# Kernel optimization log

Measured on AMD Instinct MI355X. Metric: run time of the kernel, lower is better.

Reference implementation:

```python
"""Hybrid autoregressive decoder trunk: DEPTH post-norm (DeepNorm) layers.
Each layer has two sub-layers, both modulated by the per-sequence conditioning
vector c through adaLN shift / scale / gate.
  1. Token mixing with parallel head groups. One combined input projection is
     split by columns into four head groups:
       gated short convolution | RWKV-7 time mixing |
       sliding-window GQA with attention sinks and T5 relative bias |
       S5 complex-diagonal state space.
     The four group outputs are concatenated and pass through one output projection.
  2. Hierarchical mixture of gated-MLP experts: top-1 expert group, then top-2
     experts within that group.
Residual update per sub-layer: x <- LayerNorm(ALPHA * x + (1 + gate(c)) * sublayer(x)).
Inputs:  x (BATCH, SEQ, D_MODEL) float32, c (BATCH, D_MODEL) float32, plus weights.
Output:  (BATCH, SEQ, D_MODEL).
"""
import math
import jax
import jax.numpy as jnp
from jax import lax
import numpy as np

D_MODEL = 2048
BATCH = 2
SEQ = 8192
DEPTH = 2

F32 = jnp.float32
HEAD_DIM = 64
GROUP_WIDTH = D_MODEL // 4
D_MIX = 4 * GROUP_WIDTH
CONV_WIDTH = 3
RWKV_HEADS = GROUP_WIDTH // HEAD_DIM
RWKV_DECAY_RANK = 96
RWKV_A_RANK = 96
RWKV_GATE_RANK = 128
RWKV_GN_EPS = 64e-5
ATT_HEADS = GROUP_WIDTH // HEAD_DIM
ATT_KV_HEADS = max(1, ATT_HEADS // 4)
WINDOW = 128
ATT_BLOCK = 128
N_BUCKETS = 32
NEG_INF = -1e30
S5_CH = 16
S5_GROUPS = GROUP_WIDTH // S5_CH
S5_STATE = 64
N_EXPERT_GROUPS = 4
EXPERTS_PER_GROUP = 8
N_EXPERTS = N_EXPERT_GROUPS * EXPERTS_PER_GROUP
TOP_K = 2
D_EXPERT = D_MODEL // 4
MOE_BLOCK = 128
ALPHA = (2 * DEPTH) ** 0.25
BETA = (8 * DEPTH) ** -0.25
LN_EPS = 1e-5
RW_OFF = 3 * GROUP_WIDTH
RW_COLS = 3 * GROUP_WIDTH + RWKV_DECAY_RANK + RWKV_A_RANK + RWKV_GATE_RANK
ATT_OFF = RW_OFF + RW_COLS
ATT_Q = ATT_HEADS * HEAD_DIM
ATT_KV = ATT_KV_HEADS * HEAD_DIM
S5_OFF = ATT_OFF + ATT_Q + 2 * ATT_KV
N_IN = S5_OFF + GROUP_WIDTH


def layer_norm(x, gain=None, bias=None, eps=LN_EPS):
    x32 = x.astype(F32)
    mean = jnp.mean(x32, axis=-1, keepdims=True)
    var = jnp.mean(jnp.square(x32 - mean), axis=-1, keepdims=True)
    y = (x32 - mean) * lax.rsqrt(var + eps)
    if gain is not None:
        y = y * gain.astype(F32) + bias.astype(F32)
    return y


def ada_input(x, shift, scale):
    return (layer_norm(x) * (1.0 + scale[:, None, :]) + shift[:, None, :]).astype(x.dtype)


def short_conv_mixer(b_gate, c_gate, h, conv_w):
    z = c_gate * h
    z = lax.conv_general_dilated(z, conv_w[:, None, :].astype(z.dtype), window_strides=(1,),
                                 padding=[(CONV_WIDTH - 1, 0)],
                                 dimension_numbers=('NWC', 'WIO', 'NWC'),
                                 feature_group_count=z.shape[-1])
    return b_gate * z


def wkv7_scan(r, decay, k, v, a_vec, b_vec):
    Bsz, _, H, N = r.shape

    def step(state, inp):
        r_t, w_t, k_t, v_t, a_t, b_t = inp
        sa = jnp.einsum('bhvk,bhk->bhv', state, a_t)
        state = (state * w_t[:, :, None, :] + v_t[..., :, None] * k_t[..., None, :]
                 + sa[..., :, None] * b_t[..., None, :])
        return state, jnp.einsum('bhvk,bhk->bhv', state, r_t)

    xs = tuple(jnp.swapaxes(t, 0, 1) for t in (r, decay, k, v, a_vec, b_vec))
    _, ys = lax.scan(step, jnp.zeros((Bsz, H, N, N), F32), xs)
    return jnp.swapaxes(ys, 0, 1)


def rwkv7_mixer(cols, mu, w0, w2, a0, a2, g2, k_k, k_a, r_k, gn_g, gn_b):
    Bsz, S, _ = cols.shape
    G = GROUP_WIDTH
    p = cols.astype(F32)
    p_prev = jnp.pad(p, ((0, 0), (1, 0), (0, 0)))[:, :-1]
    p = p + (p_prev - p) * mu.astype(F32)
    r, k, v = p[..., :G], p[..., G:2 * G], p[..., 2 * G:3 * G]
    o = 3 * G
    w_lo = p[..., o:o + RWKV_DECAY_RANK]
    o += RWKV_DECAY_RANK
    a_lo = p[..., o:o + RWKV_A_RANK]
    o += RWKV_A_RANK
    g_lo = p[..., o:o + RWKV_GATE_RANK]
    w = -jax.nn.softplus(-(w0 + jnp.tanh(w_lo) @ w2)) - 0.5
    decay = jnp.exp(-jnp.exp(w))
    a = jax.nn.sigmoid(a0 + a_lo @ a2)
    g = jax.nn.sigmoid(g_lo) @ g2

    def heads(t):
        return t.reshape(Bsz, S, RWKV_HEADS, HEAD_DIM)

    kk = heads(k * k_k)
    kk = kk / jnp.maximum(jnp.sqrt(jnp.sum(kk * kk, axis=-1, keepdims=True)), 1e-12)
    k = k * (1.0 + (a - 1.0) * k_a)
    rh, kh, vh = heads(r), heads(k), heads(v)
    y = wkv7_scan(rh, heads(decay), kh, vh, -kk, kk * heads(a))
    mean = jnp.mean(y, axis=-1, keepdims=True)
    var = jnp.mean(jnp.square(y - mean), axis=-1, keepdims=True)
    y = ((y - mean) * lax.rsqrt(var + RWKV_GN_EPS)).reshape(Bsz, S, G) * gn_g + gn_b
    bonus = jnp.sum(rh * kh * r_k, axis=-1, keepdims=True) * vh
    return (y + bonus.reshape(Bsz, S, G)) * g


def t5_bucket(rel):
    n = jnp.maximum(rel, 0)
    max_exact = N_BUCKETS // 2
    n_f = jnp.maximum(n, 1).astype(F32)
    large = max_exact + (jnp.log(n_f / max_exact) / math.log(WINDOW / max_exact)
                         * (N_BUCKETS - max_exact)).astype(jnp.int32)
    return jnp.where(n < max_exact, n, jnp.minimum(large, N_BUCKETS - 1))


def swa_sink_attention(q, k, v, sinks, rel_bias):
    Bsz, S, _ = q.shape
    nb = S // ATT_BLOCK
    rep = ATT_HEADS // ATT_KV_HEADS
    qb = q.astype(F32).reshape(Bsz, nb, ATT_BLOCK, ATT_KV_HEADS, rep, HEAD_DIM)

    def with_prev(t):
        t = t.astype(F32).reshape(Bsz, nb, ATT_BLOCK, ATT_KV_HEADS, HEAD_DIM)
        prev = jnp.concatenate([jnp.zeros_like(t[:, :1]), t[:, :-1]], axis=1)
        return jnp.concatenate([prev, t], axis=2)

    kw, vw = with_prev(k), with_prev(v)
    scores = jnp.einsum('bnqgrd,bnkgd->bngrqk', qb, kw) * (HEAD_DIM ** -0.5)
    qi = jnp.arange(ATT_BLOCK)[:, None]
    kj = jnp.arange(2 * ATT_BLOCK)[None, :]
    rel = qi + ATT_BLOCK - kj
    bias = rel_bias.astype(F32)[t5_bucket(rel)]
    bias = jnp.transpose(bias, (2, 0, 1)).reshape(ATT_KV_HEADS, rep, ATT_BLOCK, 2 * ATT_BLOCK)
    key_pos = jnp.arange(nb)[:, None] * ATT_BLOCK + kj - ATT_BLOCK
    valid = ((rel >= 0) & (rel < WINDOW))[None] & (key_pos >= 0)[:, None, :]
    scores = jnp.where(valid[None, :, None, None], scores + bias, NEG_INF)
    sink = jnp.broadcast_to(sinks.astype(F32).reshape(1, 1, ATT_KV_HEADS, rep, 1, 1),
                            scores.shape[:-1] + (1,))
    probs = jax.nn.softmax(jnp.concatenate([scores, sink], axis=-1), axis=-1)[..., :-1]
    out = jnp.einsum('bngrqk,bnkgd->bnqgrd', probs, vw)
    return out.reshape(Bsz, S, ATT_Q)


def s5_mixer(u, lam_re, lam_im, log_dt, b_re, b_im, c_re, c_im, d_skip, glu_w, glu_b):
    Bsz, S, _ = u.shape
    u32 = u.astype(F32).reshape(Bsz, S, S5_GROUPS, S5_CH)
    lr, li = lam_re.astype(F32), lam_im.astype(F32)
    delta = jnp.exp(log_dt.astype(F32))[:, None]
    mag = jnp.exp(lr * delta)
    ab_re, ab_im = mag * jnp.cos(li * delta), mag * jnp.sin(li * delta)
    den = lr * lr + li * li
    z_re = ((ab_re - 1.0) * lr + ab_im * li) / den
    z_im = (ab_im * lr - (ab_re - 1.0) * li) / den
    br, bi = b_re.astype(F32), b_im.astype(F32)
    bb_re = z_re[..., None] * br - z_im[..., None] * bi
    bb_im = z_re[..., None] * bi + z_im[..., None] * br
    bu_re = jnp.einsum('gpc,bsgc->bsgp', bb_re, u32)
    bu_im = jnp.einsum('gpc,bsgc->bsgp', bb_im, u32)
    a_re = jnp.broadcast_to(ab_re, (1, S) + ab_re.shape)
    a_im = jnp.broadcast_to(ab_im, (1, S) + ab_im.shape)

    def combine(e1, e2):
        a1r, a1i, b1r, b1i = e1
        a2r, a2i, b2r, b2i = e2
        return (a2r * a1r - a2i * a1i, a2r * a1i + a2i * a1r,
                a2r * b1r - a2i * b1i + b2r, a2r * b1i + a2i * b1r + b2i)

    _, _, xr, xi = lax.associative_scan(combine, (a_re, a_im, bu_re, bu_im), axis=1)
    y = (jnp.einsum('gcp,bsgp->bsgc', c_re.astype(F32), xr)
         - jnp.einsum('gcp,bsgp->bsgc', c_im.astype(F32), xi)
         + d_skip.astype(F32) * u32)
    y = jax.nn.gelu(y.reshape(Bsz, S, GROUP_WIDTH))
    return y * jax.nn.sigmoid(y @ glu_w.astype(F32) + glu_b.astype(F32))


def hierarchical_moe(h, wg, bg, we, be, w1, w3, w2):
    Bsz, S, D = h.shape
    T = Bsz * S
    ht = h.reshape(T, D)
    h32 = ht.astype(F32)
    g_probs = jax.nn.softmax(h32 @ wg.astype(F32) + bg.astype(F32), axis=-1)
    g_val, g_idx = lax.top_k(g_probs, 1)
    e_logits = (h32 @ we.astype(F32) + be.astype(F32)).reshape(T, N_EXPERT_GROUPS, EXPERTS_PER_GROUP)
    e_logits = jnp.take_along_axis(e_logits, g_idx[:, :, None], axis=1)[:, 0]
    e_val, e_idx = lax.top_k(e_logits, TOP_K)
    weights = jax.nn.softmax(e_val, axis=-1) * g_val
    expert_id = g_idx * EXPERTS_PER_GROUP + e_idx
    n_assign = T * TOP_K
    n_rows = ((n_assign + N_EXPERTS * (MOE_BLOCK - 1) + MOE_BLOCK - 1) // MOE_BLOCK) * MOE_BLOCK
    n_blocks = n_rows // MOE_BLOCK
    flat_e = expert_id.reshape(n_assign)
    flat_tok = jnp.repeat(jnp.arange(T, dtype=jnp.int32), TOP_K)
    order = jnp.argsort(flat_e)
    se, stok, sw = flat_e[order], flat_tok[order], weights.reshape(n_assign)[order]
    counts = jnp.bincount(flat_e, length=N_EXPERTS)
    padded = ((counts + MOE_BLOCK - 1) // MOE_BLOCK) * MOE_BLOCK
    pad_end = jnp.cumsum(padded)
    pad_start = pad_end - padded
    raw_start = jnp.cumsum(counts) - counts
    dest = pad_start[se] + (jnp.arange(n_assign) - raw_start[se])
    row_tok = jnp.zeros((n_rows,), jnp.int32).at[dest].set(stok)
    block_expert = jnp.minimum(
        jnp.searchsorted(pad_end, jnp.arange(n_blocks) * MOE_BLOCK, side='right'), N_EXPERTS - 1)
    xb = ht[row_tok].reshape(n_blocks, MOE_BLOCK, D)

    def expert_block(args):
        xblk, e = args
        return (jax.nn.silu(xblk @ w1[e]) * (xblk @ w3[e])) @ w2[e]

    yr = lax.map(expert_block, (xb, block_expert)).reshape(n_rows, D)
    ya = yr[dest].astype(F32) * sw[:, None]
    return jax.ops.segment_sum(ya, stok, num_segments=T).reshape(Bsz, S, D)


def setup_inputs(seed: int = 0) -> dict:
    key = jax.random.key(seed)
    keys = jax.random.split(key, 48)
    counter = [0]

    def nxt():
        k = keys[counter[0]]
        counter[0] += 1
        return k

    def nrm(shape, scale):
        return jax.random.normal(nxt(), shape, F32) * scale

    def unif(shape, lo, hi):
        return jax.random.uniform(nxt(), shape, F32, lo, hi)

    L, D, G = DEPTH, D_MODEL, GROUP_WIDTH
    col_scale = np.ones((N_IN,), np.float32)
    col_scale[RW_OFF + 2 * G:RW_OFF + 3 * G] = BETA
    col_scale[ATT_OFF + ATT_Q + ATT_KV:ATT_OFF + ATT_Q + 2 * ATT_KV] = BETA
    return {
        'x': nrm((BATCH, SEQ, D), 1.0),
        'c': nrm((BATCH, D), 1.0),
        'w_ada': nrm((L, D, 6 * D), 0.2 * D ** -0.5),
        'b_ada': nrm((L, 6 * D), 0.02),
        'ln_g': 1.0 + nrm((L, 2, D), 0.02),
        'ln_b': nrm((L, 2, D), 0.02),
        'w_in': nrm((L, D, N_IN), D ** -0.5) * jnp.asarray(col_scale),
        'w_out': nrm((L, D_MIX, D), BETA * D_MIX ** -0.5),
        'conv_w': nrm((L, CONV_WIDTH, G), CONV_WIDTH ** -0.5),
        'rwkv_mu': unif((L, RW_COLS), 0.0, 1.0),
        'rwkv_w0': jnp.linspace(-6.0, -1.0, G, dtype=F32)[None] + nrm((L, G), 0.1),
        'rwkv_w2': nrm((L, RWKV_DECAY_RANK, G), 0.1 * RWKV_DECAY_RANK ** -0.5),
        'rwkv_a0': nrm((L, G), 0.1),
        'rwkv_a2': nrm((L, RWKV_A_RANK, G), 0.5 * RWKV_A_RANK ** -0.5),
        'rwkv_g2': nrm((L, RWKV_GATE_RANK, G), RWKV_GATE_RANK ** -0.5),
        'rwkv_kk': 0.85 + nrm((L, G), 0.02),
        'rwkv_ka': 1.0 + nrm((L, G), 0.02),
        'rwkv_rk': -0.04 + nrm((L, RWKV_HEADS, HEAD_DIM), 0.02),
        'rwkv_gn_g': 1.0 + nrm((L, G), 0.02),
        'rwkv_gn_b': nrm((L, G), 0.02),
        'attn_sinks': nrm((L, ATT_HEADS), 0.5),
        'rel_bias': nrm((N_BUCKETS, ATT_HEADS), 0.5),
        's5_lambda_re': -0.5 + nrm((L, S5_GROUPS, S5_STATE), 0.01),
        's5_lambda_im': math.pi * jnp.arange(S5_STATE, dtype=F32)[None, None] + nrm((L, S5_GROUPS, S5_STATE), 0.01),
        's5_log_dt': unif((L, S5_GROUPS), math.log(1e-3), math.log(1e-1)),
        's5_b_re': nrm((L, S5_GROUPS, S5_STATE, S5_CH), (2 * S5_CH) ** -0.5),
        's5_b_im': nrm((L, S5_GROUPS, S5_STATE, S5_CH), (2 * S5_CH) ** -0.5),
        's5_c_re': nrm((L, S5_GROUPS, S5_CH, S5_STATE), S5_STATE ** -0.5),
        's5_c_im': nrm((L, S5_GROUPS, S5_CH, S5_STATE), S5_STATE ** -0.5),
        's5_d': nrm((L, S5_GROUPS, S5_CH), 0.5),
        's5_glu_w': nrm((L, G, G), G ** -0.5),
        's5_glu_b': nrm((L, G), 0.02),
        'router_group_w': nrm((L, D, N_EXPERT_GROUPS), D ** -0.5),
        'router_group_b': nrm((L, N_EXPERT_GROUPS), 0.01),
        'router_expert_w': nrm((L, D, N_EXPERTS), D ** -0.5),
        'router_expert_b': nrm((L, N_EXPERTS), 0.01),
        'moe_w1': nrm((L, N_EXPERTS, D, D_EXPERT), BETA * D ** -0.5),
        'moe_w3': nrm((L, N_EXPERTS, D, D_EXPERT), BETA * D ** -0.5),
        'moe_w2': nrm((L, N_EXPERTS, D_EXPERT, D), BETA * D_EXPERT ** -0.5),
    }


def reference(x, c, w_ada, b_ada, ln_g, ln_b, w_in, w_out, conv_w, rwkv_mu, rwkv_w0, rwkv_w2,
              rwkv_a0, rwkv_a2, rwkv_g2, rwkv_kk, rwkv_ka, rwkv_rk, rwkv_gn_g, rwkv_gn_b,
              attn_sinks, rel_bias, s5_lambda_re, s5_lambda_im, s5_log_dt, s5_b_re, s5_b_im,
              s5_c_re, s5_c_im, s5_d, s5_glu_w, s5_glu_b, router_group_w, router_group_b,
              router_expert_w, router_expert_b, moe_w1, moe_w3, moe_w2):
    dt = x.dtype
    G = GROUP_WIDTH
    for l in range(DEPTH):
        mod = (jax.nn.silu(c) @ w_ada[l] + b_ada[l]).astype(F32)
        sh1, sc1, gt1, sh2, sc2, gt2 = jnp.split(mod, 6, axis=-1)
        h = ada_input(x, sh1, sc1)
        p = h @ w_in[l]
        y_conv = short_conv_mixer(p[..., 0:G], p[..., G:2 * G], p[..., 2 * G:3 * G], conv_w[l])
        y_rwkv = rwkv7_mixer(p[..., RW_OFF:ATT_OFF], rwkv_mu[l], rwkv_w0[l], rwkv_w2[l],
                             rwkv_a0[l], rwkv_a2[l], rwkv_g2[l], rwkv_kk[l], rwkv_ka[l],
                             rwkv_rk[l], rwkv_gn_g[l], rwkv_gn_b[l])
        y_att = swa_sink_attention(p[..., ATT_OFF:ATT_OFF + ATT_Q],
                                   p[..., ATT_OFF + ATT_Q:ATT_OFF + ATT_Q + ATT_KV],
                                   p[..., ATT_OFF + ATT_Q + ATT_KV:S5_OFF],
                                   attn_sinks[l], rel_bias)
        y_ssm = s5_mixer(p[..., S5_OFF:N_IN], s5_lambda_re[l], s5_lambda_im[l], s5_log_dt[l],
                         s5_b_re[l], s5_b_im[l], s5_c_re[l], s5_c_im[l], s5_d[l],
                         s5_glu_w[l], s5_glu_b[l])
        y_mix = jnp.concatenate([t.astype(dt) for t in (y_conv, y_rwkv, y_att, y_ssm)], axis=-1) @ w_out[l]
        x = layer_norm(ALPHA * x.astype(F32) + (1.0 + gt1)[:, None, :] * y_mix.astype(F32),
                       ln_g[l, 0], ln_b[l, 0]).astype(dt)
        h = ada_input(x, sh2, sc2)
        y_moe = hierarchical_moe(h, router_group_w[l], router_group_b[l], router_expert_w[l],
                                 router_expert_b[l], moe_w1[l], moe_w3[l], moe_w2[l])
        x = layer_norm(ALPHA * x.astype(F32) + (1.0 + gt2)[:, None, :] * y_moe.astype(F32),
                       ln_g[l, 1], ln_b[l, 1]).astype(dt)
    return x
```

## Files before the change

### kernel.hip

```cpp
#include <hip/hip_runtime.h>
#include <cstdio>
#include <cstdint>
namespace pg8 {
#define PG8_LAS __attribute__((address_space(3)))
typedef unsigned short bf16_t;
typedef short bf16x8 __attribute__((ext_vector_type(8)));
typedef float f32x4 __attribute__((ext_vector_type(4)));
typedef unsigned u32x4 __attribute__((ext_vector_type(4)));
constexpr int BM = 256, BK = 64, HALF = 128, HTB = HALF * BK * 2  , STAGE_BYTES = 8 * HTB, NXCD = 8, WGM = 8;

__host__ __device__ __forceinline__ int lds_byte(int r, int c) { const int st = (r >> 4) * 2 + (c >> 5), rr = r & 15, cc = c & 31, ob = rr * 64 + cc * 2; return st * 1024 + (ob ^ (((ob >> 9) & 1) << 5)); }
__host__ __device__ __forceinline__ void stage_rc(int b, int& R, int& C) { const int st = b / 1024, sb = b % 1024, swz = sb ^ (((sb >> 9) & 1) << 5); R = (st >> 1) * 16 + swz / 64; C = (st & 1) * 32 + (swz % 64) / 2; }
__host__ __device__ __forceinline__ int perm32(int rho) { const int n = rho >> 4, i = rho & 15; return 8 * (i >> 2) + 4 * n + (i & 3); }


struct Unit { int pm, pn, po; };
struct Gemm { const bf16_t* A; const bf16_t* Bt; int K; };

struct StaticOrder {
    int nM, nN, nwg, G, c;
    __device__ void init(int M, int N, int G_, int c_) { nM = M / BM; nN = N / BM; nwg = nM * nN; G = G_; c = c_; }
    __device__ bool next(int i, Unit& u) const {
        const long L = (long)i * G + c; if (L >= nwg) return false;
        int wgid = (int)L; { const int q = nwg / NXCD, r = nwg % NXCD, xcd = wgid % NXCD, off = wgid / NXCD; wgid = (xcd < r ? xcd * (q + 1) : r * (q + 1) + (xcd - r) * q) + off; }
        const int nig = WGM * nN, gid = wgid / nig, fm = gid * WGM, gsz = (nM - fm) < WGM ? (nM - fm) : WGM;
        u.pm = fm + ((wgid % nig) % gsz); u.pn = (wgid % nig) / gsz; u.po = u.pn; return true;
    }
    __device__ __forceinline__ void a_ready(const Unit&) const {}
    __device__ __forceinline__ void done(const Unit&) const {}
};
struct GroupedOrder {
    int ntiles, npn, G, c; const int* tile_e;
    __device__ bool next(int i, Unit& u) const {
        const int L = i * G + c; if (L >= ntiles * npn) return false;
        const int t = L / npn, pn = L % npn; u.pm = t; u.po = pn; u.pn = tile_e[t] * npn + pn; return true;
    }
    __device__ __forceinline__ void a_ready(const Unit&) const {}
    __device__ __forceinline__ void done(const Unit&) const {}
};
__device__ __forceinline__ unsigned cvt_pk_bf16(float lo, float hi) { unsigned r; asm volatile("v_cvt_pk_bf16_f32 %0, %1, %2" : "=v"(r) : "v"(lo), "v"(hi)); return r; }
template <class Epi, class Sched, bool ALIGN_EPI = false, bool SP2 = false>
__device__ __forceinline__ void gemm_phase(PG8_LAS unsigned char* lds, const Gemm g, const Sched& S, const Epi& E) {
    int tid_ = threadIdx.x; asm volatile("" : "+v"(tid_));
    const int tid = tid_, wid = __builtin_amdgcn_readfirstlane(tid >> 6), lane = tid & 63, wr = wid >> 2, wc = wid & 3, fr = lane & 15, fq = lane >> 4;
    const int K = g.K, nt = K / BK;
    unsigned voffA[2], voffB[2];
#pragma unroll
    for (int i = 0; i < 2; ++i) { int R, C; stage_rc(tid * 16 + i * 8192, R, C); const int Rb = Epi::PERM ? ((R & ~31) + perm32(R & 31)) : R;
        voffA[i] = (unsigned)(R * K + C) * 2u; voffB[i] = (unsigned)(Rb * K + C) * 2u; }
    const size_t kstep = (size_t)(BK * 2);
    const size_t hstep = (size_t)HALF * K * 2;
    const size_t tstep = 2 * hstep;
    const unsigned ldsw = (unsigned)wid * 1024u;
    const int aoff = lds_byte(wr * 64 + fr, fq * 8), boff = lds_byte(wc * 32 + fr, fq * 8);
#define PG8_SA(b, h) (((b) * 2 + (h)) * HTB)
#define PG8_SB(b, h) ((4 + (b) * 2 + (h)) * HTB)
#define PG8_STAGE(bufoff, gbase, voff) do { _Pragma("unroll") for (int _i = 0; _i < 2; ++_i) \
        __builtin_amdgcn_global_load_lds((const unsigned*)((const char*)(gbase) + (voff)[_i]), (PG8_LAS unsigned*)(lds + (bufoff) + ldsw + _i * 8192), 16, 0, 0); } while (0)
#define PG8_LDA(dst, b, h) do { _Pragma("unroll") for (int m = 0; m < 4; ++m) _Pragma("unroll") for (int k = 0; k < 2; ++k) dst[m][k] = *(const PG8_LAS bf16x8*)(lds + PG8_SA(b, h) + aoff + m * 2048 + k * 1024); } while (0)
#define PG8_LDB(dst, b, h) do { _Pragma("unroll") for (int n = 0; n < 2; ++n) _Pragma("unroll") for (int k = 0; k < 2; ++k) dst[n][k] = *(const PG8_LAS bf16x8*)(lds + PG8_SB(b, h) + boff + n * 2048 + k * 1024); } while (0)
#define PG8_MMA(ai, bj, At, Bt) do { __builtin_amdgcn_s_setprio(1); _Pragma("unroll") for (int m = 0; m < 4; ++m) _Pragma("unroll") for (int n = 0; n < 2; ++n) _Pragma("unroll") for (int k = 0; k < 2; ++k) \
        acc[ai][bj][m][n] = __builtin_amdgcn_mfma_f32_16x16x32_bf16(Bt[n][k], At[m][k], acc[ai][bj][m][n], 0, 0, 0); __builtin_amdgcn_s_setprio(0); } while (0)
#define PG8_WAIT_V(n) asm volatile("s_waitcnt vmcnt(" #n ")" ::: "memory")
#define PG8_WAIT_L(n) asm volatile("s_waitcnt lgkmcnt(" #n ")" ::: "memory")
#define PG8_BAR __builtin_amdgcn_s_barrier()
#define PG8_SCHED __builtin_amdgcn_sched_barrier(0)
    Unit cur, nxt; int ui = 0;
    if (!S.next(0, cur)) return;
    f32x4 acc[2][2][4][2];
#pragma unroll
    for (int a = 0; a < 2; ++a)
#pragma unroll
        for (int b = 0; b < 2; ++b)
#pragma unroll
            for (int m = 0; m < 4; ++m)
#pragma unroll
                for (int n = 0; n < 2; ++n) acc[a][b][m][n] = (f32x4){0.f, 0.f, 0.f, 0.f};
    bf16x8 At[4][2], B0[2][2], B1[2][2];
    const char* cA = (const char*)g.A + (size_t)cur.pm * tstep; const char* cB = (const char*)g.Bt + (size_t)cur.pn * tstep;
    S.a_ready(cur);
    if constexpr (SP2) {
        PG8_STAGE(PG8_SB(0, 0), cB, voffB); PG8_STAGE(PG8_SB(0, 1), cB + hstep, voffB); PG8_STAGE(PG8_SA(0, 0), cA, voffA); PG8_STAGE(PG8_SA(0, 1), cA + hstep, voffA);
        if (wr == 1) PG8_BAR;
        PG8_WAIT_V(2); PG8_BAR;
        PG8_STAGE(PG8_SB(1, 0), cB + kstep, voffB); PG8_STAGE(PG8_SA(1, 0), cA + kstep, voffA); PG8_STAGE(PG8_SB(1, 1), cB + hstep + kstep, voffB);
        PG8_WAIT_V(6); PG8_BAR;
    } else {
        PG8_STAGE(PG8_SB(0, 0), cB, voffB); PG8_STAGE(PG8_SA(0, 0), cA, voffA); PG8_STAGE(PG8_SB(0, 1), cB + hstep, voffB); PG8_STAGE(PG8_SA(0, 1), cA + hstep, voffA);
        if (wr == 1) PG8_BAR;
        PG8_WAIT_V(4); PG8_BAR;
        PG8_STAGE(PG8_SB(1, 0), cB + kstep, voffB); PG8_STAGE(PG8_SA(1, 0), cA + kstep, voffA); PG8_STAGE(PG8_SB(1, 1), cB + hstep + kstep, voffB);
        PG8_WAIT_V(6); PG8_BAR;
    }
    for (;;) {
        const bool has_next = S.next(ui + 1, nxt);
        const char* nA = has_next ? (const char*)g.A + (size_t)nxt.pm * tstep : cA; const char* nB = has_next ? (const char*)g.Bt + (size_t)nxt.pn * tstep : cB;
        for (int t = 0; t < nt; t += 2) {
            const bool last = (t == nt - 2);
            const char* a1 = cA + (size_t)(t + 1) * kstep;
            const char* a2 = last ? nA : cA + (size_t)(t + 2) * kstep; const char* b2 = last ? nB : cB + (size_t)(t + 2) * kstep;
            const char* a3 = a2 + kstep; const char* b3 = b2 + kstep;
            if (last && has_next) S.a_ready(nxt);
            if constexpr (SP2) {
            PG8_LDB(B0, 0, 0); PG8_LDB(B1, 0, 1); PG8_SCHED; PG8_LDA(At, 0, 0); PG8_STAGE(PG8_SA(1, 1), a1 + hstep, voffA);
            PG8_WAIT_V(8); PG8_WAIT_L(0); PG8_BAR; PG8_MMA(0, 0, At, B0); PG8_MMA(0, 1, At, B1); PG8_BAR; PG8_SCHED;
            PG8_LDA(At, 0, 1); PG8_STAGE(PG8_SB(0, 0), b2, voffB); PG8_STAGE(PG8_SB(0, 1), b2 + hstep, voffB); PG8_STAGE(PG8_SA(0, 0), a2, voffA);
            PG8_WAIT_V(8); PG8_WAIT_L(0); PG8_BAR; PG8_MMA(1, 0, At, B0); PG8_MMA(1, 1, At, B1); PG8_BAR; PG8_SCHED;
            PG8_LDB(B0, 1, 0); PG8_LDB(B1, 1, 1); PG8_SCHED; PG8_LDA(At, 1, 0); PG8_STAGE(PG8_SA(0, 1), a2 + hstep, voffA);
            PG8_WAIT_V(8); PG8_WAIT_L(0); PG8_BAR; PG8_MMA(0, 0, At, B0); PG8_MMA(0, 1, At, B1); PG8_BAR; PG8_SCHED;
            PG8_LDA(At, 1, 1); PG8_STAGE(PG8_SB(1, 0), b3, voffB); PG8_STAGE(PG8_SB(1, 1), b3 + hstep, voffB); PG8_STAGE(PG8_SA(1, 0), a3, voffA);
            PG8_WAIT_V(8); PG8_WAIT_L(0); PG8_BAR; PG8_MMA(1, 0, At, B0); PG8_MMA(1, 1, At, B1); PG8_BAR; PG8_SCHED;
            } else {
            PG8_LDB(B0, 0, 0); PG8_SCHED; PG8_LDA(At, 0, 0); PG8_STAGE(PG8_SA(1, 1), a1 + hstep, voffA);
            PG8_WAIT_L(8); PG8_BAR; PG8_WAIT_L(0); PG8_MMA(0, 0, At, B0); PG8_BAR; PG8_SCHED;
            PG8_LDB(B1, 0, 1); PG8_STAGE(PG8_SB(0, 0), b2, voffB);
            PG8_BAR; PG8_WAIT_L(0); PG8_MMA(0, 1, At, B1); PG8_BAR;
            PG8_LDA(At, 0, 1); PG8_STAGE(PG8_SA(0, 0), a2, voffA);
            PG8_BAR; PG8_WAIT_L(0); PG8_MMA(1, 0, At, B0); PG8_BAR; PG8_SCHED;
            PG8_STAGE(PG8_SB(0, 1), b2 + hstep, voffB);
            PG8_WAIT_V(6); PG8_BAR; PG8_MMA(1, 1, At, B1); PG8_BAR;
            PG8_LDB(B0, 1, 0); PG8_SCHED; PG8_LDA(At, 1, 0); PG8_STAGE(PG8_SA(0, 1), a2 + hstep, voffA);
            PG8_WAIT_L(8); PG8_BAR; PG8_WAIT_L(0); PG8_MMA(0, 0, At, B0); PG8_BAR; PG8_SCHED;
            PG8_LDB(B1, 1, 1); PG8_STAGE(PG8_SB(1, 0), b3, voffB);
            PG8_BAR; PG8_WAIT_L(0); PG8_MMA(0, 1, At, B1); PG8_BAR;
            PG8_LDA(At, 1, 1); PG8_STAGE(PG8_SA(1, 0), a3, voffA);
            PG8_BAR; PG8_WAIT_L(0); PG8_MMA(1, 0, At, B0); PG8_BAR; PG8_SCHED;
            PG8_STAGE(PG8_SB(1, 1), b3 + hstep, voffB);
            PG8_WAIT_V(6); PG8_BAR; PG8_MMA(1, 1, At, B1); PG8_BAR;
            }
        }
        if constexpr (ALIGN_EPI) { if (wr == 0) PG8_BAR; }
        if constexpr (!Epi::AFTER_DRAIN) { E(acc, cur, wr, wc, fr, fq); S.done(cur); }
        if (!has_next) break;
#pragma unroll
        for (int a = 0; a < 2; ++a)
#pragma unroll
            for (int b = 0; b < 2; ++b)
#pragma unroll
                for (int m = 0; m < 4; ++m)
#pragma unroll
                    for (int n = 0; n < 2; ++n) acc[a][b][m][n] = (f32x4){0.f, 0.f, 0.f, 0.f};
        cur = nxt; cA = nA; cB = nB; ++ui;
        if constexpr (ALIGN_EPI) { if (wr == 1) PG8_BAR; }
    }
    PG8_WAIT_V(0);
    if constexpr (!ALIGN_EPI) { if (wr == 0) PG8_BAR; }
    PG8_BAR;
    if constexpr (Epi::AFTER_DRAIN) { E.fused(acc, cur, wr, wc, fr, fq, lds, wid, lane); S.done(cur); }
#undef PG8_SA
#undef PG8_SB
#undef PG8_STAGE
#undef PG8_LDA
#undef PG8_LDB
#undef PG8_MMA
#undef PG8_WAIT_V
#undef PG8_WAIT_L
#undef PG8_BAR
#undef PG8_SCHED
}
}

constexpr int D = 2048, BATCH = 2, SEQ = 8192, T = BATCH * SEQ, DEPTH = 2, GW = 512;
constexpr int RW_OFF = 3 * GW, RW_COLS = 3 * GW + 96 + 96 + 128, ATT_OFF = RW_OFF + RW_COLS, S5_OFF = ATT_OFF + 512 + 256, NIN = S5_OFF + GW, NINP = 4864;
static_assert(NIN == 4672 && ATT_OFF == 3392 && S5_OFF == 4160, "column layout");
constexpr int NEXP = 32, DEXP = 512, MAXTILES = 160, MAXROWS = MAXTILES * 256;
constexpr float ALPHA = 1.41421356237f, LN_EPS = 1e-5f, GN_EPS = 64e-5f;
constexpr int NWAVES = 8, NT = 512;
constexpr int KS_MOD = 8;

constexpr size_t MiB = 1u << 20;
constexpr size_t WS_CTL = 0, CTL_ZERO_BYTES = 1 * MiB;
constexpr size_t WS_MODP = 1 * MiB;
constexpr size_t WS_MODF = 4 * MiB;
constexpr size_t WS_WIN = 5 * MiB;
constexpr size_t WS_WOUT = 24 * MiB;
constexpr size_t WS_GLU = 32 * MiB;
constexpr size_t WS_LORA = WS_GLU + MiB / 2;
constexpr size_t WS_ROUT = 33 * MiB;
constexpr size_t WS_S5C = WS_ROUT + MiB / 2;
constexpr size_t WS_MISC = 34 * MiB;
constexpr size_t WS_W13 = 36 * MiB;
constexpr size_t WS_W2 = 164 * MiB;
constexpr size_t WS_H = 228 * MiB;
constexpr size_t WS_Z = 292 * MiB;
constexpr size_t WS_P = 420 * MiB;
constexpr size_t WS_YCAT = 572 * MiB;
constexpr size_t WS_RW = 636 * MiB;
constexpr size_t WS_RWSC = 892 * MiB;
constexpr size_t WS_YS = 894 * MiB;
constexpr size_t WS_S5E = 910 * MiB;
constexpr size_t WS_S5X = 914 * MiB;
constexpr size_t WS_WIN2 = 918 * MiB;
constexpr size_t WS_LORA2 = 937 * MiB, WS_S5C2 = 938 * MiB;
constexpr size_t WS_END = 939 * MiB;
constexpr size_t WS_XB = WS_P;
constexpr size_t WS_YR = WS_P;
constexpr size_t WS_HLO = WS_RW;
constexpr size_t WS_HMID = WS_RW + 64 * MiB;
static_assert(WS_P + (size_t)MAXROWS * 2048 * 2 <= WS_RW, "XB overlay");
constexpr size_t MI_COUNTS = 0;
constexpr size_t MI_TILEE = 64 * 1024;
constexpr size_t MI_ROUTE_E = 128 * 1024;
constexpr size_t MI_ROUTE_W = 256 * 1024;
constexpr size_t MI_DEST = 384 * 1024;
constexpr size_t MI_ROWW = 512 * 1024;
constexpr size_t S5C_LAM = 0;
constexpr size_t S5C_BB = 32 * 1024;
constexpr size_t S5C_CP = 32 * 1024 + 256 * 1024;
static_assert(S5C_CP + 32 * 16 * 128 * 2 <= MiB / 2, "S5C");
__device__ __forceinline__ constexpr size_t ws_win(int l) { return (l & 1) ? WS_WIN2 : WS_WIN; }
__device__ __forceinline__ constexpr size_t ws_lora(int l) { return (l & 1) ? WS_LORA2 : WS_LORA; }
__device__ __forceinline__ constexpr size_t ws_s5c(int l) { return (l & 1) ? WS_S5C2 : WS_S5C; }
constexpr int CW_BAR = 4096;

constexpr int RING_OFF = 0, RING_BYTES = 131072;
constexpr int XTRA_OFF = RING_BYTES;
constexpr int LDSCTL_OFF = XTRA_OFF + 16384, MISC_OFF = LDSCTL_OFF + 320;
constexpr int LDS_BYTES = LDSCTL_OFF + 1024;
static_assert(LDS_BYTES <= 163840, "LDS");

#define GAS __attribute__((address_space(1)))
#define LAS __attribute__((address_space(3)))
#define DI __device__ __forceinline__
typedef unsigned short bf16;
typedef unsigned v4u __attribute__((ext_vector_type(4)));
typedef unsigned v2u __attribute__((ext_vector_type(2)));
typedef float f32x4 __attribute__((ext_vector_type(4)));
typedef float f32x2 __attribute__((ext_vector_type(2)));
typedef int i32x2 __attribute__((ext_vector_type(2)));
typedef short bf16x8 __attribute__((ext_vector_type(8)));
typedef GAS unsigned gu32;
#define RLX_AGENT __ATOMIC_RELAXED, __HIP_MEMORY_SCOPE_AGENT
#define LDS_WAIT() asm volatile("s_waitcnt lgkmcnt(0)" ::: "memory")
#define VM_WAIT() asm volatile("s_waitcnt vmcnt(0)" ::: "memory")
using pg8::cvt_pk_bf16;
DI float bf_lo(unsigned u) { return __builtin_bit_cast(float, u << 16); }
DI float bf_hi(unsigned u) { return __builtin_bit_cast(float, u & 0xffff0000u); }
DI float bf1(bf16 b) { return __builtin_bit_cast(float, (unsigned)b << 16); }
DI float sigmoidf_(float x) { return 1.f / (1.f + __expf(-x)); }
DI float siluf_(float x) { return x / (1.f + __expf(-x)); }
DI float tanhf_(float x) { const float e = __expf(-2.f * fabsf(x)); const float t = (1.f - e) / (1.f + e); return x < 0.f ? -t : t; }
DI float gelu_tanh(float x) { const float u = 0.7978845608028654f * (x + 0.044715f * x * x * x); return 0.5f * x * (1.f + tanhf_(u)); }
DI float wave_sum(float v) {
#pragma unroll
    for (int o = 1; o < 64; o <<= 1) v += __shfl_xor(v, o);
    return v;
}
DI bf16x8 as_frag(v4u v) { return __builtin_bit_cast(bf16x8, v); }
#define MFMA16(a, b, c) __builtin_amdgcn_mfma_f32_16x16x32_bf16((a), (b), (c), 0, 0, 0)

#define XB_TMO      128
#define XB_XCNT(j)  (256  + 64 * (j))
#define XB_XSUB(j)  (1280 + 64 * (j))
#define XB_XGEN(j)  (2304 + 64 * (j))
#define XB_TOP      3328
#define XB_TOPGEN   3392
#define XCD_BAR_WORDS 3456
#define XB_SPIN_CAP (1u << 18)
__device__ __forceinline__ unsigned xb_ld(unsigned* p)              { return __hip_atomic_load(p, __ATOMIC_RELAXED, __HIP_MEMORY_SCOPE_AGENT); }
__device__ __forceinline__ unsigned xb_add(unsigned* p, unsigned v) { return __hip_atomic_fetch_add(p, v, __ATOMIC_RELAXED, __HIP_MEMORY_SCOPE_AGENT); }
__device__ __forceinline__ unsigned xb_xcc_id() { return (unsigned)__builtin_amdgcn_s_getreg((3 << 11) | 20) & 0xFu; }
#define XB_SPIN(cond, bar) do { unsigned _sp = 0; while (cond) { __builtin_amdgcn_s_sleep(1); \
    if ((++_sp & 255u) == 0u) { if (xb_ld(&(bar)[XB_TMO])) break; if (_sp > XB_SPIN_CAP) { atomicAdd(&(bar)[XB_TMO], 1u); break; } } } } while (0)
struct XcdBarrier { unsigned* bar; unsigned x; volatile LAS unsigned* st; };
__device__ __forceinline__ XcdBarrier xcd_barrier_post(unsigned* bar, volatile LAS unsigned* st) {
    XcdBarrier b; b.bar = bar; b.x = xb_xcc_id(); b.st = st;
    if (threadIdx.x == 0) (void)xb_add(&bar[XB_XCNT(b.x)], 1u);
    return b;
}
__device__ __forceinline__ void xcd_barrier_complete(unsigned* bar, unsigned x, unsigned& nloc, unsigned& nx) {
    const unsigned G = gridDim.x * gridDim.y * gridDim.z;
    unsigned sum, cnt, mine, sp = 0u;
    for (;;) {
        sum = 0u; cnt = 0u; mine = 0u;
#pragma unroll
        for (unsigned j = 0; j < 16; ++j) { const unsigned c = xb_ld(&bar[XB_XCNT(j)]); sum += c; cnt += (c > 0u) ? 1u : 0u; mine = (j == x) ? c : mine; }
        if (sum == G) break;
        __builtin_amdgcn_s_sleep(1);
        if ((++sp & 255u) == 0u) { if (xb_ld(&bar[XB_TMO])) break; if (sp > XB_SPIN_CAP) { atomicAdd(&bar[XB_TMO], 1u); break; } }
    }
    nloc = mine > 0u ? mine : 1u; nx = cnt > 0u ? cnt : 1u;
}
__device__ __forceinline__ void xcd_barrier(const XcdBarrier& b) {
    asm volatile("s_waitcnt vmcnt(0)" ::: "memory");
    __syncthreads();
    if (threadIdx.x == 0) {
        unsigned* bar = b.bar;
        __builtin_amdgcn_s_waitcnt(0);
        unsigned nloc = b.st[0], nx = b.st[1];
        if (nloc == 0u) { xcd_barrier_complete(bar, b.x, nloc, nx); b.st[0] = nloc; b.st[1] = nx; }
        const unsigned old = xb_add(&bar[XB_XSUB(b.x)], 1u);
        const unsigned gen = old / nloc;
        if (old + 1u == (gen + 1u) * nloc) {
            __builtin_amdgcn_fence(__ATOMIC_RELEASE, "agent");
            asm volatile("s_waitcnt vmcnt(0)" ::: "memory");
            const unsigned og = xb_add(&bar[XB_TOP], 1u);
            const unsigned tg = og / nx;
            if (og + 1u == (tg + 1u) * nx) xb_add(&bar[XB_TOPGEN], 1u);
            else XB_SPIN(xb_ld(&bar[XB_TOPGEN]) == tg, bar);
            __builtin_amdgcn_fence(__ATOMIC_ACQUIRE, "agent");
            xb_add(&bar[XB_XGEN(b.x)], 1u);
            asm volatile("s_waitcnt vmcnt(0)" ::: "memory");
        } else {
            XB_SPIN(xb_ld(&bar[XB_XGEN(b.x)]) == gen, bar);
            __builtin_amdgcn_fence(__ATOMIC_ACQUIRE, "agent");
            asm volatile("s_waitcnt vmcnt(0)" ::: "memory");
        }
    }
    __syncthreads();
}

struct Frame {
    LAS unsigned char* lds;
    int tid, lane, wave, G, blk;
};
struct Args { const float* in[39]; float* out; unsigned char* ws; int ph_lo, ph_hi; };
typedef const __attribute__((address_space(4))) Args* KArgs;
DI KArgs launder(KArgs p) { asm volatile("" : "+s"(p)); return p; }
enum { I_X = 0, I_C, I_WADA, I_BADA, I_LNG, I_LNB, I_WIN, I_WOUT, I_CONVW, I_MU, I_W0, I_W2, I_A0, I_A2, I_G2, I_KK, I_KA, I_RK, I_GNG, I_GNB,
       I_SINKS, I_RELB, I_LRE, I_LIM, I_LOGDT, I_BRE, I_BIM, I_CRE, I_CIM, I_S5D, I_GLUW, I_GLUB, I_RGW, I_RGB, I_REW, I_REB, I_MW1, I_MW3, I_MW2 };

DI Frame mkframe(LAS unsigned char* lds) {
    Frame F; int t = threadIdx.x; asm volatile("" : "+v"(t)); int g = gridDim.x, b = blockIdx.x; asm volatile("" : "+s"(g), "+s"(b));
    F.lds = lds; F.tid = t; F.lane = t & 63; F.wave = __builtin_amdgcn_readfirstlane(t >> 6); F.G = g; F.blk = b; return F;
}
DI float mod_val(KArgs A, int l, int b, int col) {
    const float* mp = (const float*)(A->ws + WS_MODP) + ((size_t)(l * KS_MOD) * 2 + b) * 12288 + col;
    float s = A->in[I_BADA][l * 12288 + col];
#pragma unroll
    for (int ks = 0; ks < KS_MOD; ++ks) s += mp[(size_t)ks * 2 * 12288];
    return s;
}
template <bool PARTIAL = false>
DI void stage_mod(KArgs A, LAS float* dst, int l, int which, float add, int tid) {
    const float* mf = (const float*)(A->ws + WS_MODF) + (size_t)l * 2 * 12288 + which * 2048;
    for (int i = tid; i < 2 * 2048; i += NT) { const int b = i >> 11, c = i & 2047; dst[i] = add + (PARTIAL ? mod_val(A, l, b, which * 2048 + c) : mf[b * 12288 + c]); }
}
DI void mod_finalize(KArgs A, const Frame& F, int l) {
    float* mf = (float*)(A->ws + WS_MODF) + (size_t)l * 2 * 12288;
    for (int i = F.blk * NT + F.tid; i < 2 * 12288; i += F.G * NT) { const int b = i / 12288, c = i % 12288; mf[i] = mod_val(A, l, b, c); }
}
constexpr int TSCR = 64 * 65 * 4;
DI void transpose_item(const float* W, int K, int N, bf16* WT, int k0, int n0, int drow0, LAS float* scr, int lane) {
    f32x4 r[16]; const int rs = lane >> 4, cj = 4 * (lane & 15);
#pragma unroll
    for (int i = 0; i < 16; ++i) r[i] = *(const GAS f32x4*)(W + (size_t)(k0 + 4 * i + rs) * N + n0 + cj);
#pragma unroll
    for (int i = 0; i < 16; ++i) { LAS float* d = scr + (4 * i + rs) * 65 + cj; d[0] = r[i].x; d[1] = r[i].y; d[2] = r[i].z; d[3] = r[i].w; }
    LDS_WAIT(); asm volatile("" ::: "memory");
    const int c = lane & 7;
#pragma unroll
    for (int j = 0; j < 8; ++j) { const int n = (lane >> 3) + 8 * j; const LAS float* q = scr + (8 * c) * 65 + n;
        v4u o; o.x = cvt_pk_bf16(q[0 * 65], q[1 * 65]); o.y = cvt_pk_bf16(q[2 * 65], q[3 * 65]); o.z = cvt_pk_bf16(q[4 * 65], q[5 * 65]); o.w = cvt_pk_bf16(q[6 * 65], q[7 * 65]);
        *(GAS v4u*)(WT + (size_t)(drow0 + n) * K + k0 + 8 * c) = o; }
    LDS_WAIT(); asm volatile("" ::: "memory");
}
DI void phase_wprep_a(KArgs A, const Frame& F, int l, int wid, int nw) {
    LAS float* scr = (LAS float*)(F.lds + RING_OFF + F.wave * TSCR);
    const int gw = wid, NGW = nw;
    { const float* W = A->in[I_WIN] + (size_t)l * D * NIN; bf16* WT = (bf16*)(A->ws + ws_win(l));
      constexpr int NB = NIN / 64, ITEMS = (D / 64) * NB;
      for (int it = gw; it < ITEMS; it += NGW) { const int kb = it / NB, nb = it % NB; transpose_item(W, D, NIN, WT, 64 * kb, 64 * nb, 64 * nb, scr, F.lane); }
      for (int i = gw * 64 + F.lane; i < (NINP - NIN) * D / 8; i += NGW * 64) *(GAS v4u*)(WT + (size_t)NIN * D + (size_t)i * 8) = (v4u){0u, 0u, 0u, 0u};
    }
    const int gt = wid * 64 + F.lane, NGT = nw * 64;
    { bf16* L0 = (bf16*)(A->ws + ws_lora(l)); bf16* L1 = L0 + 512 * 96; bf16* L2 = L1 + 512 * 96;
      const float* w2 = A->in[I_W2] + (size_t)l * 96 * 512; const float* a2 = A->in[I_A2] + (size_t)l * 96 * 512; const float* g2 = A->in[I_G2] + (size_t)l * 128 * 512;
      for (int i = gt; i < 512 * 96; i += NGT) { const int n = i / 96, k = i % 96; L0[i] = (bf16)(cvt_pk_bf16(w2[k * 512 + n], 0.f) & 0xffffu); L1[i] = (bf16)(cvt_pk_bf16(a2[k * 512 + n], 0.f) & 0xffffu); }
      for (int i = gt; i < 512 * 128; i += NGT) { const int n = i / 128, k = i % 128; L2[i] = (bf16)(cvt_pk_bf16(g2[k * 512 + n], 0.f) & 0xffffu); }
    }
    { unsigned char* sc = A->ws + ws_s5c(l);
      for (int i = gt; i < 32 * 64; i += NGT) { const int g = i >> 6;
          const float lr = A->in[I_LRE][l * 2048 + i], li = A->in[I_LIM][l * 2048 + i], dt = expf(A->in[I_LOGDT][l * 32 + g]);
          const float mag = expf(lr * dt), ar = mag * cosf(li * dt), ai = mag * sinf(li * dt);
          float pr = ar, pi = ai;
#pragma unroll
          for (int s = 0; s < 6; ++s) { const float nr = pr * pr - pi * pi, ni = 2.f * pr * pi; pr = nr; pi = ni; }
          ((f32x4*)(sc + S5C_LAM))[i] = (f32x4){ar, ai, pr, pi};
          const float den = lr * lr + li * li, zr = ((ar - 1.f) * lr + ai * li) / den, zi = (ai * lr - (ar - 1.f) * li) / den;
          float* bb = (float*)(sc + S5C_BB) + (size_t)i * 32;
          const float* br = A->in[I_BRE] + ((size_t)l * 2048 + i) * 16; const float* bi = A->in[I_BIM] + ((size_t)l * 2048 + i) * 16;
#pragma unroll
          for (int c = 0; c < 16; ++c) { bb[c] = zr * br[c] - zi * bi[c]; bb[16 + c] = zr * bi[c] + zi * br[c]; } }
      bf16* cp = (bf16*)(sc + S5C_CP);
      for (int i = gt; i < 32 * 16 * 128; i += NGT) { const int k = i & 127, gc = i >> 7, p = k >> 1;
          const float v = (k & 1) ? -A->in[I_CIM][((size_t)l * 512 + gc) * 64 + p] : A->in[I_CRE][((size_t)l * 512 + gc) * 64 + p];
          cp[i] = (bf16)(cvt_pk_bf16(v, 0.f) & 0xffffu); }
    }
    {
        constexpr int NCG = 12288 / 256, ITEMS = NCG * KS_MOD, ROWS = D / KS_MOD;
        for (int it = gw; it < ITEMS; it += NGW) {
            const int ll = l, r = it, cg = r / KS_MOD, ks = r % KS_MOD, col = cg * 256 + 4 * F.lane;
            const float* wp = A->in[I_WADA] + ((size_t)ll * D + ks * ROWS) * 12288 + col; const float* cv = A->in[I_C] + ks * ROWS;
            f32x4 a0 = {0.f, 0.f, 0.f, 0.f}, a1 = {0.f, 0.f, 0.f, 0.f};
#pragma unroll 8
            for (int k = 0; k < ROWS; ++k) { const f32x4 w = *(const GAS f32x4*)(wp + (size_t)k * 12288); const float s0 = siluf_(cv[k]), s1 = siluf_(cv[D + k]); a0 += w * s0; a1 += w * s1; }
            float* mp = (float*)(A->ws + WS_MODP) + ((size_t)(ll * KS_MOD + ks) * 2) * 12288 + col;
            *(GAS f32x4*)mp = a0; *(GAS f32x4*)(mp + 12288) = a1;
        }
    }
}
DI void phase_wprep_b(KArgs A, const Frame& F, int l, int wv0, int nwv) {
    LAS float* scr = (LAS float*)(F.lds + RING_OFF + F.wave * TSCR);
    const int gw = F.blk * NWAVES + F.wave - wv0, NGW = nwv;
    if (gw < 0) return;
    constexpr int IT_O = (D / 64) * (D / 64), IT_G = (512 / 64) * (512 / 64), IT_13 = (D / 64) * (DEXP / 64), IT_2 = (DEXP / 64) * (D / 64);
    constexpr int TOTAL = IT_O + IT_G + NEXP * (2 * IT_13 + IT_2);
    for (int it = gw; it < TOTAL; it += NGW) {
        int r = it;
        if (r < IT_O) { const int nbk = D / 64, kb = r / nbk, nb = r % nbk; transpose_item(A->in[I_WOUT] + (size_t)l * D * D, D, D, (bf16*)(A->ws + WS_WOUT), 64 * kb, 64 * nb, 64 * nb, scr, F.lane); continue; } r -= IT_O;
        if (r < IT_G) { const int nbk = 512 / 64, kb = r / nbk, nb = r % nbk; transpose_item(A->in[I_GLUW] + (size_t)l * 512 * 512, 512, 512, (bf16*)(A->ws + WS_GLU), 64 * kb, 64 * nb, 64 * nb, scr, F.lane); continue; } r -= IT_G;
        const int e = r / (2 * IT_13 + IT_2); r %= (2 * IT_13 + IT_2);
        if (r < 2 * IT_13) { const int which = r / IT_13, rr = r % IT_13, nbk = DEXP / 64, kb = rr / nbk, nb = rr % nbk, n0 = 64 * nb;
            const float* W = A->in[which ? I_MW3 : I_MW1] + ((size_t)l * NEXP + e) * D * DEXP;
            const int drow0 = e * 1024 + (n0 >> 7) * 256 + which * 128 + (n0 & 127);
            transpose_item(W, D, DEXP, (bf16*)(A->ws + WS_W13), 64 * kb, n0, drow0, scr, F.lane); continue; }
        r -= 2 * IT_13;
        { const int nbk = D / 64, kb = r / nbk, nb = r % nbk; const float* W = A->in[I_MW2] + ((size_t)l * NEXP + e) * DEXP * D;
          transpose_item(W, DEXP, D, (bf16*)(A->ws + WS_W2), 64 * kb, 64 * nb, e * 2048 + 64 * nb, scr, F.lane); }
    }
    { bf16* hi = (bf16*)(A->ws + WS_ROUT); bf16* lo = hi + 48 * 2048;
      for (int i = gw * 64 + F.lane; i < 48 * 2048; i += NGW * 64) { const int j = i >> 11, k = i & 2047;
          float w = 0.f; if (j < 4) w = A->in[I_RGW][((size_t)l * D + k) * 4 + j]; else if (j < 36) w = A->in[I_REW][((size_t)l * D + k) * 32 + (j - 4)];
          const unsigned h = cvt_pk_bf16(w, 0.f) & 0xffffu; const float wl = w - bf_lo(h);
          hi[i] = (bf16)h; lo[i] = (bf16)(cvt_pk_bf16(wl, 0.f) & 0xffffu); } }
}

DI void row_stats(const f32x4 (&v)[8], float& mean, float& rstd) {
    float s = 0.f;
#pragma unroll
    for (int j = 0; j < 8; ++j) s += (v[j].x + v[j].y) + (v[j].z + v[j].w);
    mean = wave_sum(s) * (1.f / D); float s2 = 0.f;
#pragma unroll
    for (int j = 0; j < 8; ++j) { const f32x4 d = v[j] - mean; s2 += (d.x * d.x + d.y * d.y) + (d.z * d.z + d.w * d.w); }
    rstd = 1.f / sqrtf(wave_sum(s2) * (1.f / D) + LN_EPS);
}
DI void ada_store(const f32x4 (&v)[8], const LAS float* sc1p, const LAS float* sh, bf16* hrow, bf16* lorow, int lane) {
    float mean, rstd; row_stats(v, mean, rstd);
#pragma unroll
    for (int j = 0; j < 8; ++j) { const int c = 4 * (lane + 64 * j);
        const f32x4 a = *(const LAS f32x4*)(sc1p + c), b = *(const LAS f32x4*)(sh + c);
        const f32x4 h = (v[j] - mean) * rstd * a + b;
        v2u o; o.x = cvt_pk_bf16(h.x, h.y); o.y = cvt_pk_bf16(h.z, h.w);
        *(GAS v2u*)(hrow + c) = o;
        if (lorow) { v2u q; q.x = cvt_pk_bf16(h.x - bf_lo(o.x), h.y - bf_hi(o.x)); q.y = cvt_pk_bf16(h.z - bf_lo(o.y), h.w - bf_hi(o.y)); *(GAS v2u*)(lorow + c) = q; } }
}
DI void phase_ln_in(KArgs A, const Frame& F, int l) {
    LAS float* ms = (LAS float*)(F.lds + RING_OFF);
    stage_mod<true>(A, ms + 4096, l, 0, 0.f, F.tid); stage_mod<true>(A, ms, l, 1, 1.f, F.tid);
    mod_finalize(A, F, l);
    __syncthreads();
    const int gw = F.blk * NWAVES + F.wave, NGW = F.G * NWAVES;
    const float* x = A->in[I_X]; bf16* H = (bf16*)(A->ws + WS_H);
    for (int row = gw; row < T; row += NGW) { const int b = row >> 13;
        const GAS f32x4* xr = (const GAS f32x4*)(x + (size_t)row * D) + F.lane; f32x4 v[8];
#pragma unroll
        for (int j = 0; j < 8; ++j) v[j] = xr[64 * j];
        ada_store(v, ms + b * 2048, ms + 4096 + b * 2048, H + (size_t)row * D, nullptr, F.lane); }
    __syncthreads();
}

struct EpiP {
    static constexpr bool PERM = true, AFTER_DRAIN = false;
    bf16* O; int ldc;
    DI void operator()(const f32x4 (&acc)[2][2][4][2], const pg8::Unit& u, int wr, int wc, int fr, int fq) const {
        const int row0 = u.pm * 256 + wr * 64 + fr, col0 = u.po * 256 + wc * 32 + 8 * fq;
#pragma unroll
        for (int ai = 0; ai < 2; ++ai)
#pragma unroll
            for (int m = 0; m < 4; ++m) { bf16* rowp = O + (size_t)(row0 + ai * 128 + m * 16) * ldc + col0;
#pragma unroll
                for (int bj = 0; bj < 2; ++bj) { const f32x4 v0 = acc[ai][bj][m][0], v1 = acc[ai][bj][m][1];
                    v4u w; w.x = cvt_pk_bf16(v0[0], v0[1]); w.y = cvt_pk_bf16(v0[2], v0[3]); w.z = cvt_pk_bf16(v1[0], v1[1]); w.w = cvt_pk_bf16(v1[2], v1[3]);
                    *(GAS v4u*)(rowp + bj * 128) = w; } }
    }
};
struct EpiGlu {
    static constexpr bool PERM = true, AFTER_DRAIN = false;
    const bf16* YS; bf16* O; const float* bias;
    DI void operator()(const f32x4 (&acc)[2][2][4][2], const pg8::Unit& u, int wr, int wc, int fr, int fq) const {
        const int row0 = u.pm * 256 + wr * 64 + fr, col0 = u.po * 256 + wc * 32 + 8 * fq;
#pragma unroll
        for (int ai = 0; ai < 2; ++ai)
#pragma unroll
            for (int m = 0; m < 4; ++m) { const int row = row0 + ai * 128 + m * 16;
#pragma unroll
                for (int bj = 0; bj < 2; ++bj) { const int col = col0 + bj * 128;
                    const v4u y = *(const GAS v4u*)(YS + (size_t)row * 512 + col);
                    const f32x4 b0 = *(const GAS f32x4*)(bias + col), b1 = *(const GAS f32x4*)(bias + col + 4);
                    const f32x4 v0 = acc[ai][bj][m][0] + b0, v1 = acc[ai][bj][m][1] + b1;
                    v4u w;
                    w.x = cvt_pk_bf16(bf_lo(y.x) * sigmoidf_(v0[0]), bf_hi(y.x) * sigmoidf_(v0[1]));
                    w.y = cvt_pk_bf16(bf_lo(y.y) * sigmoidf_(v0[2]), bf_hi(y.y) * sigmoidf_(v0[3]));
                    w.z = cvt_pk_bf16(bf_lo(y.z) * sigmoidf_(v1[0]), bf_hi(y.z) * sigmoidf_(v1[1]));
                    w.w = cvt_pk_bf16(bf_lo(y.w) * sigmoidf_(v1[2]), bf_hi(y.w) * sigmoidf_(v1[3]));
                    *(GAS v4u*)(O + (size_t)row * D + 1536 + col) = w; } }
    }
};
struct EpiZ {
    static constexpr bool PERM = false, AFTER_DRAIN = false;
    const float* X; float* Z; const LAS float* g1p;
    DI void operator()(const f32x4 (&acc)[2][2][4][2], const pg8::Unit& u, int wr, int wc, int fr, int fq) const {
        const int row0 = u.pm * 256 + wr * 64 + fr, col0 = u.po * 256 + wc * 32 + 4 * fq; const int b = (u.pm * 256) >> 13;
        f32x4 gv[2][2];
#pragma unroll
        for (int bj = 0; bj < 2; ++bj)
#pragma unroll
            for (int n = 0; n < 2; ++n) gv[bj][n] = *(const LAS f32x4*)(g1p + b * 2048 + col0 + bj * 128 + n * 16);
#pragma unroll
        for (int ai = 0; ai < 2; ++ai)
#pragma unroll
            for (int m = 0; m < 4; ++m) { const size_t ro = (size_t)(row0 + ai * 128 + m * 16) * D + col0;
#pragma unroll
                for (int bj = 0; bj < 2; ++bj)
#pragma unroll
                    for (int n = 0; n < 2; ++n) { const f32x4 xv = *(const GAS f32x4*)(X + ro + bj * 128 + n * 16);
                        *(GAS f32x4*)(Z + ro + bj * 128 + n * 16) = xv * ALPHA + gv[bj][n] * acc[ai][bj][m][n]; } }
    }
};
struct EpiMoeA {
    static constexpr bool PERM = true, AFTER_DRAIN = false;
    bf16* O;
    DI void operator()(const f32x4 (&acc)[2][2][4][2], const pg8::Unit& u, int wr, int wc, int fr, int fq) const {
        const int row0 = u.pm * 256 + wr * 64 + fr, col0 = u.po * 128 + wc * 32 + 8 * fq;
#pragma unroll
        for (int ai = 0; ai < 2; ++ai)
#pragma unroll
            for (int m = 0; m < 4; ++m) { const f32x4 a0 = acc[ai][0][m][0], a1 = acc[ai][0][m][1], b0 = acc[ai][1][m][0], b1 = acc[ai][1][m][1];
                v4u w; w.x = cvt_pk_bf16(siluf_(a0[0]) * b0[0], siluf_(a0[1]) * b0[1]); w.y = cvt_pk_bf16(siluf_(a0[2]) * b0[2], siluf_(a0[3]) * b0[3]);
                w.z = cvt_pk_bf16(siluf_(a1[0]) * b1[0], siluf_(a1[1]) * b1[1]); w.w = cvt_pk_bf16(siluf_(a1[2]) * b1[2], siluf_(a1[3]) * b1[3]);
                *(GAS v4u*)(O + (size_t)(row0 + ai * 128 + m * 16) * DEXP + col0) = w; }
    }
};
struct EpiMoeB {
    static constexpr bool PERM = true, AFTER_DRAIN = false;
    bf16* O; const float* roww;
    DI void operator()(const f32x4 (&acc)[2][2][4][2], const pg8::Unit& u, int wr, int wc, int fr, int fq) const {
        const int row0 = u.pm * 256 + wr * 64 + fr, col0 = u.po * 256 + wc * 32 + 8 * fq;
#pragma unroll
        for (int ai = 0; ai < 2; ++ai)
#pragma unroll
            for (int m = 0; m < 4; ++m) { const int row = row0 + ai * 128 + m * 16; const float s = roww[row]; bf16* rowp = O + (size_t)row * D + col0;
#pragma unroll
                for (int bj = 0; bj < 2; ++bj) { const f32x4 v0 = acc[ai][bj][m][0] * s, v1 = acc[ai][bj][m][1] * s;
                    v4u w; w.x = cvt_pk_bf16(v0[0], v0[1]); w.y = cvt_pk_bf16(v0[2], v0[3]); w.z = cvt_pk_bf16(v1[0], v1[1]); w.w = cvt_pk_bf16(v1[2], v1[3]);
                    *(GAS v4u*)(rowp + bj * 128) = w; } }
    }
};

DI void conv_part(KArgs A, const Frame& F, int l, int blk0, int nblk) {
    const bf16* P = (const bf16*)(A->ws + WS_P); bf16* Y = (bf16*)(A->ws + WS_YCAT); const float* cw = A->in[I_CONVW] + (size_t)l * 3 * GW;
    for (int i = (F.blk - blk0) * NT + F.tid; i < T * 64; i += nblk * NT) { const int t = i >> 6, c = (i & 63) * 8, ts = t & (SEQ - 1);
        const bf16* pr = P + (size_t)t * NINP + c;
        const v4u bg = *(const GAS v4u*)pr, c0 = *(const GAS v4u*)(pr + 512), h0 = *(const GAS v4u*)(pr + 1024);
        v4u c1 = {0u, 0u, 0u, 0u}, h1 = c1, c2 = c1, h2 = c1;
        if (ts >= 1) { c1 = *(const GAS v4u*)(pr - NINP + 512); h1 = *(const GAS v4u*)(pr - NINP + 1024); }
        if (ts >= 2) { c2 = *(const GAS v4u*)(pr - 2 * NINP + 512); h2 = *(const GAS v4u*)(pr - 2 * NINP + 1024); }
        const unsigned bgv[4] = {bg.x, bg.y, bg.z, bg.w}, c0v[4] = {c0.x, c0.y, c0.z, c0.w}, h0v[4] = {h0.x, h0.y, h0.z, h0.w}, c1v[4] = {c1.x, c1.y, c1.z, c1.w},
                       h1v[4] = {h1.x, h1.y, h1.z, h1.w}, c2v[4] = {c2.x, c2.y, c2.z, c2.w}, h2v[4] = {h2.x, h2.y, h2.z, h2.w};
        unsigned o[4];
#pragma unroll
        for (int k = 0; k < 4; ++k) {
            const float w0a = cw[c + 2 * k], w1a = cw[GW + c + 2 * k], w2a = cw[2 * GW + c + 2 * k], w0b = cw[c + 2 * k + 1], w1b = cw[GW + c + 2 * k + 1], w2b = cw[2 * GW + c + 2 * k + 1];
            const float ya = bf_lo(bgv[k]) * (w0a * bf_lo(c2v[k]) * bf_lo(h2v[k]) + w1a * bf_lo(c1v[k]) * bf_lo(h1v[k]) + w2a * bf_lo(c0v[k]) * bf_lo(h0v[k]));
            const float yb = bf_hi(bgv[k]) * (w0b * bf_hi(c2v[k]) * bf_hi(h2v[k]) + w1b * bf_hi(c1v[k]) * bf_hi(h1v[k]) + w2b * bf_hi(c0v[k]) * bf_hi(h0v[k]));
            o[k] = cvt_pk_bf16(ya, yb); }
        *(GAS v4u*)(Y + (size_t)t * D + c) = (v4u){o[0], o[1], o[2], o[3]}; }
}

constexpr int AK_PITCH = 144, AV_PITCH = 528;
constexpr int ATT_K_OFF = 0, ATT_V_OFF = 256 * AK_PITCH, ATT_B_OFF = ATT_V_OFF + 64 * AV_PITCH;
DI void attn_part(KArgs A, const Frame& F, int l, int blk0, int nblk, int item0, int item1) {
    const bf16* P = (const bf16*)(A->ws + WS_P); bf16* Y = (bf16*)(A->ws + WS_YCAT);
    LAS unsigned char* Ks = F.lds + RING_OFF + ATT_K_OFF; LAS unsigned char* Vs = F.lds + RING_OFF + ATT_V_OFF; LAS float* Bs = (LAS float*)(F.lds + RING_OFF + ATT_B_OFF);
    const int lane = F.lane, fr = lane & 15, fq = lane >> 4, w = F.wave;
    for (int item = item0 + (F.blk - blk0); item < item1; item += nblk) {
        const int b = item >> 7, g = (item >> 6) & 1, n = item & 63;
        const int tok0 = b * SEQ + 128 * (n - 1);
        for (int id = F.tid; id < 2048; id += NT) { const int key = id & 255, part = id >> 8; const bool ok = (n > 0) || (key >= 128);
            v4u kv = {0u, 0u, 0u, 0u}, vv = {0u, 0u, 0u, 0u};
            if (ok) { const bf16* src = P + (size_t)(tok0 + key) * NINP + ATT_OFF + 512 + 64 * g + 8 * part; kv = *(const GAS v4u*)src; vv = *(const GAS v4u*)(src + 128); }
            *(LAS v4u*)(Ks + key * AK_PITCH + 16 * part) = kv;
            LAS bf16* vd = (LAS bf16*)(Vs + (8 * part) * AV_PITCH) + key;
            vd[0 * (AV_PITCH / 2)] = (bf16)(vv.x & 0xffffu); vd[1 * (AV_PITCH / 2)] = (bf16)(vv.x >> 16); vd[2 * (AV_PITCH / 2)] = (bf16)(vv.y & 0xffffu); vd[3 * (AV_PITCH / 2)] = (bf16)(vv.y >> 16);
            vd[4 * (AV_PITCH / 2)] = (bf16)(vv.z & 0xffffu); vd[5 * (AV_PITCH / 2)] = (bf16)(vv.z >> 16); vd[6 * (AV_PITCH / 2)] = (bf16)(vv.w & 0xffffu); vd[7 * (AV_PITCH / 2)] = (bf16)(vv.w >> 16); }
        { const int r = F.tid >> 7, rel = F.tid & 127;
          int bucket = rel; if (rel >= 16) { bucket = 16 + (int)(logf((float)rel * (1.f / 16.f)) / logf(8.f) * 16.f); bucket = bucket < 31 ? bucket : 31; }
          Bs[r * 128 + rel] = A->in[I_RELB][bucket * 8 + 4 * g + r]; }
        __syncthreads();
        const int qi = 16 * w + fr, qtok = b * SEQ + 128 * n + qi;
#pragma unroll 1
        for (int r = 0; r < 4; ++r) { const int h = 4 * g + r;
            const bf16* qp = P + (size_t)qtok * NINP + ATT_OFF + 64 * h + 8 * fq;
            const bf16x8 q0 = as_frag(*(const GAS v4u*)qp), q1 = as_frag(*(const GAS v4u*)(qp + 32));
            const float sink = A->in[I_SINKS][l * 8 + h];
            f32x4 s[9]; float mx = sink;
#pragma unroll
            for (int kt = 0; kt < 9; ++kt) { const int nt = w + kt;
                const LAS unsigned char* kp = Ks + (16 * nt + fr) * AK_PITCH + 16 * fq;
                f32x4 acc = {0.f, 0.f, 0.f, 0.f};
                acc = MFMA16(as_frag(*(const LAS v4u*)kp), q0, acc); acc = MFMA16(as_frag(*(const LAS v4u*)(kp + 64)), q1, acc);
#pragma unroll
                for (int i = 0; i < 4; ++i) { const int j = 16 * nt + 4 * fq + i, rel = qi + 128 - j; const bool ok = (rel >= 0) && (rel < 128) && ((n > 0) || (j >= 128));
                    const float sc = ok ? acc[i] * 0.125f + Bs[r * 128 + (rel & 127)] : -1e30f; acc[i] = sc; mx = fmaxf(mx, sc); }
                s[kt] = acc; }
            mx = fmaxf(mx, __shfl_xor(mx, 16)); mx = fmaxf(mx, __shfl_xor(mx, 32));
            float den = 0.f;
#pragma unroll
            for (int kt = 0; kt < 9; ++kt)
#pragma unroll
                for (int i = 0; i < 4; ++i) { const float p = s[kt][i] > -1e29f ? __expf(s[kt][i] - mx) : 0.f; s[kt][i] = p; den += p; }
            den += __shfl_xor(den, 16); den += __shfl_xor(den, 32); den += __expf(sink - mx);
            const float inv = 1.f / den;
            f32x4 o[4];
#pragma unroll
            for (int dt = 0; dt < 4; ++dt) o[dt] = (f32x4){0.f, 0.f, 0.f, 0.f};
#pragma unroll
            for (int sp = 0; sp < 5; ++sp) { const int k0 = 2 * sp, k1 = 2 * sp + 1;
                v4u pf; pf.x = cvt_pk_bf16(s[k0][0], s[k0][1]); pf.y = cvt_pk_bf16(s[k0][2], s[k0][3]);
                if (k1 < 9) { pf.z = cvt_pk_bf16(s[k1 < 9 ? k1 : 8][0], s[k1 < 9 ? k1 : 8][1]); pf.w = cvt_pk_bf16(s[k1 < 9 ? k1 : 8][2], s[k1 < 9 ? k1 : 8][3]); } else { pf.z = 0u; pf.w = 0u; }
                int t0 = w + k0, t1 = w + k1; t1 = t1 < 16 ? t1 : 15;
#pragma unroll
                for (int dt = 0; dt < 4; ++dt) { const LAS unsigned char* vp = Vs + (16 * dt + fr) * AV_PITCH + 8 * fq;
                    const v2u va = *(const LAS v2u*)(vp + 32 * t0), vb = *(const LAS v2u*)(vp + 32 * t1);
                    o[dt] = MFMA16(as_frag((v4u){va.x, va.y, vb.x, vb.y}), as_frag(pf), o[dt]); } }
            bf16* op = Y + (size_t)qtok * D + 1024 + 64 * h + 4 * fq;
#pragma unroll
            for (int dt = 0; dt < 4; ++dt) { v2u ov; ov.x = cvt_pk_bf16(o[dt][0] * inv, o[dt][1] * inv); ov.y = cvt_pk_bf16(o[dt][2] * inv, o[dt][3] * inv); *(GAS v2u*)(op + 16 * dt) = ov; }
        }
        __syncthreads();
    }
}

DI void lerp8(const bf16* cur, const bf16* prv, bool has_prev, const float* mu, float (&o)[8]) {
    const v4u a = *(const GAS v4u*)cur; v4u b = {0u, 0u, 0u, 0u}; if (has_prev) b = *(const GAS v4u*)prv;
    const f32x4 m0 = *(const GAS f32x4*)mu, m1 = *(const GAS f32x4*)(mu + 4);
    const float av[8] = {bf_lo(a.x), bf_hi(a.x), bf_lo(a.y), bf_hi(a.y), bf_lo(a.z), bf_hi(a.z), bf_lo(a.w), bf_hi(a.w)};
    const float bv[8] = {bf_lo(b.x), bf_hi(b.x), bf_lo(b.y), bf_hi(b.y), bf_lo(b.z), bf_hi(b.z), bf_lo(b.w), bf_hi(b.w)};
    const float mv[8] = {m0.x, m0.y, m0.z, m0.w, m1.x, m1.y, m1.z, m1.w};
#pragma unroll
    for (int i = 0; i < 8; ++i) o[i] = av[i] + (bv[i] - av[i]) * mv[i];
}
DI void lerp4(const bf16* cur, const bf16* prv, bool has_prev, const float* mu, float (&o)[4]) {
    const v2u a = *(const GAS v2u*)cur; v2u b = {0u, 0u}; if (has_prev) b = *(const GAS v2u*)prv;
    const f32x4 m0 = *(const GAS f32x4*)mu;
    o[0] = bf_lo(a.x) + (bf_lo(b.x) - bf_lo(a.x)) * m0.x; o[1] = bf_hi(a.x) + (bf_hi(b.x) - bf_hi(a.x)) * m0.y;
    o[2] = bf_lo(a.y) + (bf_lo(b.y) - bf_lo(a.y)) * m0.z; o[3] = bf_hi(a.y) + (bf_hi(b.y) - bf_hi(a.y)) * m0.w;
}
constexpr size_t RWB = (size_t)T * GW;
DI void rwkv_prep_part(KArgs A, const Frame& F, int l, int blk0, int nblk) {
    const bf16* P = (const bf16*)(A->ws + WS_P); float* RW = (float*)(A->ws + WS_RW); f32x4* SC = (f32x4*)(A->ws + WS_RWSC);
    const bf16* L0 = (const bf16*)(A->ws + ws_lora(l)); const bf16* L1 = L0 + 512 * 96; const bf16* L2 = L1 + 512 * 96;
    const float* mu = A->in[I_MU] + (size_t)l * RW_COLS;
    const int lane = F.lane, fr = lane & 15, fq = lane >> 4;
    const int gw = (F.blk - blk0) * NWAVES + F.wave, NGW = nblk * NWAVES;
    for (int item = gw; item < (T / 16) * 8; item += NGW) {
        const int tg = item >> 3, h = item & 7, t = tg * 16 + fr; const bool hp = (t & (SEQ - 1)) != 0;
        const bf16* pc = P + (size_t)t * NINP + RW_OFF; const bf16* pp = pc - NINP;
        bf16x8 fw[3], fa[3], fg[4];
#pragma unroll
        for (int s = 0; s < 3; ++s) { float v[8]; const int c = 1536 + 32 * s + 8 * fq; lerp8(pc + c, pp + c, hp, mu + c, v);
            v4u o; o.x = cvt_pk_bf16(tanhf_(v[0]), tanhf_(v[1])); o.y = cvt_pk_bf16(tanhf_(v[2]), tanhf_(v[3])); o.z = cvt_pk_bf16(tanhf_(v[4]), tanhf_(v[5])); o.w = cvt_pk_bf16(tanhf_(v[6]), tanhf_(v[7])); fw[s] = as_frag(o); }
#pragma unroll
        for (int s = 0; s < 3; ++s) { float v[8]; const int c = 1632 + 32 * s + 8 * fq; lerp8(pc + c, pp + c, hp, mu + c, v);
            v4u o; o.x = cvt_pk_bf16(v[0], v[1]); o.y = cvt_pk_bf16(v[2], v[3]); o.z = cvt_pk_bf16(v[4], v[5]); o.w = cvt_pk_bf16(v[6], v[7]); fa[s] = as_frag(o); }
#pragma unroll
        for (int s = 0; s < 4; ++s) { float v[8]; const int c = 1728 + 32 * s + 8 * fq; lerp8(pc + c, pp + c, hp, mu + c, v);
            v4u o; o.x = cvt_pk_bf16(sigmoidf_(v[0]), sigmoidf_(v[1])); o.y = cvt_pk_bf16(sigmoidf_(v[2]), sigmoidf_(v[3])); o.z = cvt_pk_bf16(sigmoidf_(v[4]), sigmoidf_(v[5])); o.w = cvt_pk_bf16(sigmoidf_(v[6]), sigmoidf_(v[7])); fg[s] = as_frag(o); }
        float ss = 0.f;
#pragma unroll
        for (int nt = 0; nt < 4; ++nt) { const int c = 64 * h + 16 * nt + 4 * fq; float k4[4]; lerp4(pc + 512 + c, pp + 512 + c, hp, mu + 512 + c, k4);
            const f32x4 kkw = *(const GAS f32x4*)(A->in[I_KK] + l * GW + c);
#pragma unroll
            for (int i = 0; i < 4; ++i) { const float kq = k4[i] * kkw[i]; ss += kq * kq; } }
        ss += __shfl_xor(ss, 16); ss += __shfl_xor(ss, 32);
        const float inv = 1.f / fmaxf(sqrtf(ss), 1e-12f);
        float br = 0.f, kr = 0.f, rkr = 0.f;
#pragma unroll 1
        for (int nt = 0; nt < 4; ++nt) { const int cb = 64 * h + 16 * nt, nrow = cb + fr;
            f32x4 aw = {0.f, 0.f, 0.f, 0.f}, ac = aw, ag = aw;
#pragma unroll
            for (int s = 0; s < 3; ++s) { aw = MFMA16(as_frag(*(const GAS v4u*)(L0 + nrow * 96 + 32 * s + 8 * fq)), fw[s], aw); ac = MFMA16(as_frag(*(const GAS v4u*)(L1 + nrow * 96 + 32 * s + 8 * fq)), fa[s], ac); }
#pragma unroll
            for (int s = 0; s < 4; ++s) ag = MFMA16(as_frag(*(const GAS v4u*)(L2 + nrow * 128 + 32 * s + 8 * fq)), fg[s], ag);
            const int c = cb + 4 * fq;
            float r4[4], k4[4], v4[4]; lerp4(pc + c, pp + c, hp, mu + c, r4); lerp4(pc + 512 + c, pp + 512 + c, hp, mu + 512 + c, k4); lerp4(pc + 1024 + c, pp + 1024 + c, hp, mu + 1024 + c, v4);
            const f32x4 w0 = *(const GAS f32x4*)(A->in[I_W0] + l * GW + c), a0 = *(const GAS f32x4*)(A->in[I_A0] + l * GW + c), kkw = *(const GAS f32x4*)(A->in[I_KK] + l * GW + c), kaw = *(const GAS f32x4*)(A->in[I_KA] + l * GW + c),
                        rkw = *(const GAS f32x4*)(A->in[I_RK] + l * GW + c);
            f32x4 o_wr, o_kp, o_de, o_v, o_g, o_al, o_be;
#pragma unroll
            for (int i = 0; i < 4; ++i) {
                const float x = -(w0[i] + aw[i]);
                const float sp = (x > 20.f) ? x : log1pf(__expf(x));
                const float wv = -sp - 0.5f, de = __expf(-__expf(wv));
                const float a = sigmoidf_(a0[i] + ac[i]);
                const float kn = k4[i] * kkw[i] * inv, be = kn * a;
                const float kpv = k4[i] * (1.f + (a - 1.f) * kaw[i]);
                o_al[i] = -kn; o_be[i] = be; o_de[i] = de; o_wr[i] = de * r4[i]; o_kp[i] = kpv; o_v[i] = v4[i]; o_g[i] = ag[i];
                br += be * r4[i]; kr += kpv * r4[i]; rkr += r4[i] * kpv * rkw[i]; }
            const size_t o = (size_t)t * GW + c;
            *(GAS f32x4*)(RW + 0 * RWB + o) = o_al; *(GAS f32x4*)(RW + 1 * RWB + o) = o_de; *(GAS f32x4*)(RW + 2 * RWB + o) = o_wr; *(GAS f32x4*)(RW + 3 * RWB + o) = o_kp;
            *(GAS f32x4*)(RW + 4 * RWB + o) = o_be; *(GAS f32x4*)(RW + 5 * RWB + o) = o_v; *(GAS f32x4*)(RW + 6 * RWB + o) = o_g; }
        br += __shfl_xor(br, 16); br += __shfl_xor(br, 32); kr += __shfl_xor(kr, 16); kr += __shfl_xor(kr, 32); rkr += __shfl_xor(rkr, 16); rkr += __shfl_xor(rkr, 32);
        if (fq == 0) SC[(size_t)t * 8 + h] = (f32x4){br, kr, rkr, 0.f};
    }
}

template <bool FINAL>
DI void s5_pass(KArgs A, const Frame& F, int l, int blk0, int nblk) {
    const bf16* P = (const bf16*)(A->ws + WS_P); const unsigned char* sc = A->ws + ws_s5c(l);
    f32x2* E = (f32x2*)(A->ws + WS_S5E); const f32x2* X0 = (const f32x2*)(A->ws + WS_S5X); bf16* YS = (bf16*)(A->ws + WS_YS);
    const int lane = F.lane, fr = lane & 15, fq = lane >> 4;
    const int gw = (F.blk - blk0) * NWAVES + F.wave, NGW = nblk * NWAVES;
    constexpr int XP = 272;
    LAS unsigned char* xs = F.lds + RING_OFF + F.wave * (32 * XP);
    for (int item = gw; item < BATCH * 32 * 128; item += NGW) {
        const int b = item >> 12, g = (item >> 7) & 31, ch = item & 127, t0 = b * SEQ + 64 * ch;
        const f32x4 lam = ((const f32x4*)(sc + S5C_LAM))[g * 64 + lane];
        float bre[16], bim[16];
        { const f32x4* bp = (const f32x4*)((const float*)(sc + S5C_BB) + (size_t)(g * 64 + lane) * 32);
#pragma unroll
          for (int q = 0; q < 4; ++q) { const f32x4 a = bp[q], c = bp[4 + q]; bre[4 * q] = a.x; bre[4 * q + 1] = a.y; bre[4 * q + 2] = a.z; bre[4 * q + 3] = a.w; bim[4 * q] = c.x; bim[4 * q + 1] = c.y; bim[4 * q + 2] = c.z; bim[4 * q + 3] = c.w; } }
        const bf16* up = P + (size_t)(t0 + lane) * NINP + S5_OFF + 16 * g;
        const v4u u0 = *(const GAS v4u*)up, u1 = *(const GAS v4u*)(up + 8);
        const unsigned uw[8] = {u0.x, u0.y, u0.z, u0.w, u1.x, u1.y, u1.z, u1.w};
        float xr = 0.f, xi = 0.f;
        if (FINAL) { const f32x2 x0 = X0[(size_t)item * 64 + lane]; xr = x0.x; xi = x0.y; }
        bf16x8 cf[4];
        if (FINAL) {
#pragma unroll
            for (int s = 0; s < 4; ++s) cf[s] = as_frag(*(const GAS v4u*)((const bf16*)(sc + S5C_CP) + (size_t)(g * 16 + fr) * 128 + 32 * s + 8 * fq)); }
#pragma unroll 1
        for (int half = 0; half < 2; ++half) {
#pragma unroll 4
            for (int tt = 0; tt < 32; ++tt) { const int tl = half * 32 + tt;
                float br_ = 0.f, bi_ = 0.f;
#pragma unroll
                for (int k = 0; k < 8; ++k) { const unsigned uu = (unsigned)__builtin_amdgcn_readlane((int)uw[k], tl);
                    const float ua = bf_lo(uu), ub = bf_hi(uu);
                    br_ += bre[2 * k] * ua + bre[2 * k + 1] * ub; bi_ += bim[2 * k] * ua + bim[2 * k + 1] * ub; }
                const float nr = lam.x * xr - lam.y * xi + br_, ni = lam.x * xi + lam.y * xr + bi_; xr = nr; xi = ni;
                if (FINAL) *(LAS unsigned*)(xs + tt * XP + 4 * lane) = cvt_pk_bf16(xr, xi); }
            if (FINAL) {
                LDS_WAIT();
#pragma unroll
                for (int mt = 0; mt < 2; ++mt) { f32x4 acc = {0.f, 0.f, 0.f, 0.f};
#pragma unroll
                    for (int s = 0; s < 4; ++s) acc = MFMA16(cf[s], as_frag(*(const LAS v4u*)(xs + (16 * mt + fr) * XP + 64 * s + 16 * fq)), acc);
                    const int t = t0 + half * 32 + 16 * mt + fr, c = 16 * g + 4 * fq;
                    const v2u uq = *(const GAS v2u*)(P + (size_t)t * NINP + S5_OFF + c); const f32x4 dk = *(const GAS f32x4*)(A->in[I_S5D] + l * GW + c);
                    const float y0 = gelu_tanh(acc[0] + dk.x * bf_lo(uq.x)), y1 = gelu_tanh(acc[1] + dk.y * bf_hi(uq.x)), y2 = gelu_tanh(acc[2] + dk.z * bf_lo(uq.y)), y3 = gelu_tanh(acc[3] + dk.w * bf_hi(uq.y));
                    v2u o; o.x = cvt_pk_bf16(y0, y1); o.y = cvt_pk_bf16(y2, y3); *(GAS v2u*)(YS + (size_t)t * GW + c) = o; }
                LDS_WAIT();
            }
        }
        if (!FINAL) E[(size_t)item * 64 + lane] = (f32x2){xr, xi};
    }
}
DI void s5_carry(KArgs A, const Frame& F, int l, int blk0) {
    const int i = (F.blk - blk0) * NT + F.tid; if (i < 0 || i >= BATCH * 32 * 64) return;
    const int bg = i >> 6, p = i & 63, g = bg & 31;
    const f32x4 lam = ((const f32x4*)(A->ws + ws_s5c(l) + S5C_LAM))[g * 64 + p];
    const f32x2* E = (const f32x2*)(A->ws + WS_S5E) + (size_t)bg * 128 * 64 + p; f32x2* X0 = (f32x2*)(A->ws + WS_S5X) + (size_t)bg * 128 * 64 + p;
    float xr = 0.f, xi = 0.f;
#pragma unroll 1
    for (int c0 = 0; c0 < 128; c0 += 8) { f32x2 e[8];
#pragma unroll
        for (int k = 0; k < 8; ++k) e[k] = E[(size_t)(c0 + k) * 64];
#pragma unroll
        for (int k = 0; k < 8; ++k) { X0[(size_t)(c0 + k) * 64] = (f32x2){xr, xi}; const float nr = lam.z * xr - lam.w * xi + e[k].x, ni = lam.z * xi + lam.w * xr + e[k].y; xr = nr; xi = ni; } }
}

template <int CTRL> DI float dppf(float x) { return __builtin_bit_cast(float, __builtin_amdgcn_update_dpp(0, __builtin_bit_cast(int, x), CTRL, 0xF, 0xF, true)); }
DI float allsum16(float x) { x += dppf<0xB1>(x); x += dppf<0x4E>(x); x += dppf<0x141>(x); x += dppf<0x140>(x); return x; }
constexpr int SCH = 32;
constexpr int SB_VEC = 5 * SCH * 64 * 4, SB_V = SCH * 16 * 4, SB_SC = SCH * 8, SB_BYTES = SB_VEC + SB_V + SB_SC;
DI void rwkv_scan(KArgs A, const Frame& F) {
    const int bh = F.blk >> 2, q = F.blk & 3, b = bh >> 3, h = bh & 7;
    const float* RW = (const float*)(A->ws + WS_RW); const f32x4* SC = (const f32x4*)(A->ws + WS_RWSC); float* Yo = (float*)(A->ws + WS_RW) + 7 * RWB;
    const int lane = F.lane, w = F.wave;
    const bool loader = (w >= 4); const int lt = F.tid - 256;
    const int rho = lane >> 4, kq = lane & 15;
    f32x2 sa = {0.f, 0.f}, sb = {0.f, 0.f};
    constexpr int NCH = SEQ / SCH;
#define SCAN_LOAD(c_) do { const size_t tb_ = (size_t)b * SEQ + (size_t)(c_) * SCH; \
        _Pragma("unroll") for (int i = 0; i < 10; ++i) { const int idx = lt + 256 * i, arr = idx >> 9, rem = idx & 511, row = rem >> 4, c4 = rem & 15; \
            rv[i] = *(const GAS f32x4*)(RW + (size_t)arr * RWB + (tb_ + row) * GW + 64 * h + 4 * c4); } \
        if (lt < 128) { const int row = lt >> 2, c4 = lt & 3; rvv = *(const GAS f32x4*)(RW + 5 * RWB + (tb_ + row) * GW + 64 * h + 16 * q + 4 * c4); } \
        else if (lt < 128 + SCH) { rsc = SC[(tb_ + (lt - 128)) * 8 + h]; } } while (0)
#define SCAN_STORE(buf_) do { LAS unsigned char* base_ = F.lds + RING_OFF + (buf_) * SB_BYTES; \
        _Pragma("unroll") for (int i = 0; i < 10; ++i) { const int idx = lt + 256 * i; *(LAS f32x4*)(base_ + idx * 16) = rv[i]; } \
        if (lt < 128) *(LAS f32x4*)(base_ + SB_VEC + lt * 16) = rvv; \
        else if (lt < 128 + SCH) *(LAS f32x2*)(base_ + SB_VEC + SB_V + (lt - 128) * 8) = (f32x2){rsc.x, rsc.y}; } while (0)
#define SCAN_LD(P_, t_) do { const LAS unsigned char* p_ = base + (t_) * 256 + 16 * kq; \
        P_##al = *(const LAS f32x4*)(p_); P_##de = *(const LAS f32x4*)(p_ + 1 * SCH * 256); P_##wr = *(const LAS f32x4*)(p_ + 2 * SCH * 256); \
        P_##kp = *(const LAS f32x4*)(p_ + 3 * SCH * 256); P_##be = *(const LAS f32x4*)(p_ + 4 * SCH * 256); \
        P_##vt = *(const LAS float*)(base + SB_VEC + ((t_) * 16 + 4 * w + rho) * 4); P_##sc = *(const LAS f32x2*)(base + SB_VEC + SB_V + (t_) * 8); } while (0)
#define SCAN_STEP(P_, t_) do { \
        f32x2 pa2 = sa * (f32x2){P_##al.x, P_##al.y} + sb * (f32x2){P_##al.z, P_##al.w}, py2 = sa * (f32x2){P_##wr.x, P_##wr.y} + sb * (f32x2){P_##wr.z, P_##wr.w}; \
        float pa = allsum16(pa2.x + pa2.y), py = allsum16(py2.x + py2.y); \
        sa = sa * (f32x2){P_##de.x, P_##de.y} + (f32x2){P_##kp.x, P_##kp.y} * P_##vt + (f32x2){P_##be.x, P_##be.y} * pa; \
        sb = sb * (f32x2){P_##de.z, P_##de.w} + (f32x2){P_##kp.z, P_##kp.w} * P_##vt + (f32x2){P_##be.z, P_##be.w} * pa; \
        const float y_ = py + pa * P_##sc.x + P_##vt * P_##sc.y; ysel = (kq == ((t_) & 15)) ? y_ : ysel; } while (0)
    if (loader) { f32x4 rv[10], rvv = {0.f, 0.f, 0.f, 0.f}, rsc = rvv; SCAN_LOAD(0); SCAN_STORE(0); }
    __syncthreads();
#pragma unroll 1
    for (int c = 0; c < NCH; ++c) {
        if (loader) {
            if (c + 1 < NCH) { f32x4 rv[10], rvv = {0.f, 0.f, 0.f, 0.f}, rsc = rvv; SCAN_LOAD(c + 1); SCAN_STORE((c + 1) & 1); }
        } else {
            const LAS unsigned char* base = F.lds + RING_OFF + (c & 1) * SB_BYTES;
            const size_t tb = (size_t)b * SEQ + (size_t)c * SCH;
            float* yp = Yo + (tb + kq) * GW + 64 * h + 16 * q + 4 * w + rho;
            f32x4 A_al, A_de, A_wr, A_kp, A_be, B_al, B_de, B_wr, B_kp, B_be; float A_vt, B_vt; f32x2 A_sc, B_sc; float ysel = 0.f;
            SCAN_LD(A_, 0);
#pragma unroll
            for (int t = 0; t < SCH; t += 2) {
                SCAN_LD(B_, t + 1); __builtin_amdgcn_sched_barrier(0);
                SCAN_STEP(A_, t); __builtin_amdgcn_sched_barrier(0);
                if (t + 2 < SCH) SCAN_LD(A_, t + 2);
                __builtin_amdgcn_sched_barrier(0);
                SCAN_STEP(B_, t + 1); __builtin_amdgcn_sched_barrier(0);
                if ((t & 15) == 14) yp[(size_t)(t - 14) * GW] = ysel;
            }
        }
        __syncthreads();
    }
#undef SCAN_LD
#undef SCAN_STEP
}
DI void rwkv_post_part(KArgs A, const Frame& F, int l, int blk0, int nblk) {
    const float* RW = (const float*)(A->ws + WS_RW); const f32x4* SC = (const f32x4*)(A->ws + WS_RWSC); bf16* Y = (bf16*)(A->ws + WS_YCAT);
    const int gw = (F.blk - blk0) * NWAVES + F.wave, NGW = nblk * NWAVES, c = 8 * F.lane, h = F.lane >> 3;
    const f32x4 g0 = *(const GAS f32x4*)(A->in[I_GNG] + l * GW + c), g1 = *(const GAS f32x4*)(A->in[I_GNG] + l * GW + c + 4), b0 = *(const GAS f32x4*)(A->in[I_GNB] + l * GW + c), b1 = *(const GAS f32x4*)(A->in[I_GNB] + l * GW + c + 4);
    for (int t = gw; t < T; t += NGW) { const size_t o = (size_t)t * GW + c;
        const f32x4 y0 = *(const GAS f32x4*)(RW + 7 * RWB + o), y1 = *(const GAS f32x4*)(RW + 7 * RWB + o + 4), v0 = *(const GAS f32x4*)(RW + 5 * RWB + o), v1 = *(const GAS f32x4*)(RW + 5 * RWB + o + 4),
                    q0 = *(const GAS f32x4*)(RW + 6 * RWB + o), q1 = *(const GAS f32x4*)(RW + 6 * RWB + o + 4);
        const float rkr = SC[(size_t)t * 8 + h].z;
        float s = (y0.x + y0.y) + (y0.z + y0.w) + (y1.x + y1.y) + (y1.z + y1.w);
        s += __shfl_xor(s, 1); s += __shfl_xor(s, 2); s += __shfl_xor(s, 4);
        const float mean = s * (1.f / 64.f); const f32x4 d0 = y0 - mean, d1 = y1 - mean;
        float s2 = (d0.x * d0.x + d0.y * d0.y) + (d0.z * d0.z + d0.w * d0.w) + (d1.x * d1.x + d1.y * d1.y) + (d1.z * d1.z + d1.w * d1.w);
        s2 += __shfl_xor(s2, 1); s2 += __shfl_xor(s2, 2); s2 += __shfl_xor(s2, 4);
        const float rstd = 1.f / sqrtf(s2 * (1.f / 64.f) + GN_EPS);
        const f32x4 r0 = (d0 * rstd * g0 + b0 + v0 * rkr) * q0, r1 = (d1 * rstd * g1 + b1 + v1 * rkr) * q1;
        v4u ov; ov.x = cvt_pk_bf16(r0.x, r0.y); ov.y = cvt_pk_bf16(r0.z, r0.w); ov.z = cvt_pk_bf16(r1.x, r1.y); ov.w = cvt_pk_bf16(r1.z, r1.w);
        *(GAS v4u*)(Y + (size_t)t * D + 512 + c) = ov; }
}

DI void phase_ln2(KArgs A, const Frame& F, int l) {
    if (l + 1 < DEPTH) mod_finalize(A, F, l + 1);
    LAS float* ms = (LAS float*)(F.lds + RING_OFF);
    stage_mod(A, ms + 4096, l, 3, 0.f, F.tid); stage_mod(A, ms, l, 4, 1.f, F.tid);
    __syncthreads();
    const int gw = F.blk * NWAVES + F.wave, NGW = F.G * NWAVES;
    float* Z = (float*)(A->ws + WS_Z); bf16* H = (bf16*)(A->ws + WS_H); bf16* HL = (bf16*)(A->ws + WS_HLO);
    const float* lg = A->in[I_LNG] + (size_t)(l * 2 + 0) * D; const float* lb = A->in[I_LNB] + (size_t)(l * 2 + 0) * D;
    for (int row = gw; row < T; row += NGW) { const int b = row >> 13;
        GAS f32x4* zr = (GAS f32x4*)(Z + (size_t)row * D) + F.lane; f32x4 v[8];
#pragma unroll
        for (int j = 0; j < 8; ++j) v[j] = zr[64 * j];
        float mean, rstd; row_stats(v, mean, rstd);
#pragma unroll
        for (int j = 0; j < 8; ++j) { const int c = 4 * (F.lane + 64 * j); v[j] = (v[j] - mean) * rstd * *(const GAS f32x4*)(lg + c) + *(const GAS f32x4*)(lb + c); zr[64 * j] = v[j]; }
        ada_store(v, ms + b * 2048, ms + 4096 + b * 2048, H + (size_t)row * D, nullptr, F.lane); }
    __syncthreads();
}
DI void phase_router(KArgs A, const Frame& F, int l) {
    LAS int* cnt = (LAS int*)(F.lds + RING_OFF);
    LAS float* lg = (LAS float*)(F.lds + RING_OFF + 1024);
    if (F.tid < 32) cnt[F.tid] = 0;
    __syncthreads();
    const bf16* H = (const bf16*)(A->ws + WS_H); const bf16* HL = (const bf16*)(A->ws + WS_HLO);
    const bf16* Wh = (const bf16*)(A->ws + WS_ROUT); const bf16* Wl = Wh + 48 * 2048;
    const int lane = F.lane, fr = lane & 15, fq = lane >> 4;
    for (int grp = F.blk * 4 + F.wave; F.wave < 4 && grp < T / 16; grp += F.G * 4) {
        const int t0 = grp * 16;
        f32x4 acc[3] = {{0.f, 0.f, 0.f, 0.f}, {0.f, 0.f, 0.f, 0.f}, {0.f, 0.f, 0.f, 0.f}};
        const bf16* hp = H + (size_t)(t0 + fr) * D + 8 * fq;
#pragma unroll 2
        for (int s = 0; s < 64; ++s) { const bf16x8 xh = as_frag(*(const GAS v4u*)(hp + 32 * s));
#pragma unroll
            for (int nt = 0; nt < 3; ++nt) { const size_t wo = (size_t)(16 * nt + fr) * D + 32 * s + 8 * fq;
                const bf16x8 wh = as_frag(*(const GAS v4u*)(Wh + wo)), wl = as_frag(*(const GAS v4u*)(Wl + wo));
                acc[nt] = MFMA16(wh, xh, acc[nt]); acc[nt] = MFMA16(wl, xh, acc[nt]); } }
        LAS float* my = lg + F.wave * (16 * 48);
#pragma unroll
        for (int nt = 0; nt < 3; ++nt)
#pragma unroll
            for (int i = 0; i < 4; ++i) my[fr * 48 + 16 * nt + 4 * fq + i] = acc[nt][i];
        LDS_WAIT();
        if (lane < 16) { const int t = t0 + lane; const LAS float* q = my + lane * 48;
            float gl[4]; int gi = 0; float gm = -3.4e38f;
#pragma unroll
            for (int j = 0; j < 4; ++j) { gl[j] = q[j] + A->in[I_RGB][l * 4 + j]; if (gl[j] > gm) { gm = gl[j]; gi = j; } }
            float gs = 0.f;
#pragma unroll
            for (int j = 0; j < 4; ++j) gs += __expf(gl[j] - gm);
            const float gval = 1.f / gs;
            float e1 = -3.4e38f, e2 = -3.4e38f; int i1 = 0, i2 = 0;
            for (int j = 0; j < 8; ++j) { const float v = q[4 + 8 * gi + j] + A->in[I_REB][l * 32 + 8 * gi + j];
                if (v > e1) { e2 = e1; i2 = i1; e1 = v; i1 = j; } else if (v > e2) { e2 = v; i2 = j; } }
            const float w2 = gval / (1.f + __expf(e1 - e2)), w1 = gval - w2;
            const int id1 = 8 * gi + i1, id2 = 8 * gi + i2;
            ((i32x2*)(A->ws + WS_MISC + MI_ROUTE_E))[t] = (i32x2){id1, id2};
            ((f32x2*)(A->ws + WS_MISC + MI_ROUTE_W))[t] = (f32x2){w1, w2};
            __hip_atomic_fetch_add(&cnt[id1], 1, __ATOMIC_RELAXED, __HIP_MEMORY_SCOPE_WORKGROUP); __hip_atomic_fetch_add(&cnt[id2], 1, __ATOMIC_RELAXED, __HIP_MEMORY_SCOPE_WORKGROUP); }
        LDS_WAIT();
    }
    __syncthreads();
    if (F.tid < 32) ((int*)(A->ws + WS_MISC + MI_COUNTS))[F.blk * 32 + F.tid] = cnt[F.tid];
    __syncthreads();
}
DI void phase_dispatch(KArgs A, const Frame& F) {
    LAS int* tot = (LAS int*)(F.lds + RING_OFF);
    LAS int* pre = tot + 32; LAS int* pst = tot + 64; LAS int* part = tot + 96; LAS int* ids = part + 16 * 64; LAS int* dst = ids + 128;
    const int* counts = (const int*)(A->ws + WS_MISC + MI_COUNTS);
    { const int e = F.tid & 31, pt = F.tid >> 5; int s = 0, sp = 0;
      for (int k = 0; k < 16; ++k) { const int bb = pt * 16 + k; if (bb < F.G) { const int c = counts[bb * 32 + e]; s += c; if (bb < F.blk) sp += c; } }
      part[pt * 64 + e] = s; part[pt * 64 + 32 + e] = sp; }
    __syncthreads();
    if (F.tid < 32) { int s = 0, sp = 0; for (int k = 0; k < 16; ++k) { s += part[k * 64 + F.tid]; sp += part[k * 64 + 32 + F.tid]; } tot[F.tid] = s; pre[F.tid] = sp; }
    if (F.tid >= 64 && F.tid < 64 + 64) { const int tk = F.tid - 64; const i32x2 e = ((const i32x2*)(A->ws + WS_MISC + MI_ROUTE_E))[F.blk * 64 + tk]; ids[2 * tk] = e.x; ids[2 * tk + 1] = e.y; }
    __syncthreads();
    if (F.tid == 0) { int s = 0; for (int e = 0; e < 32; ++e) { pst[e] = s; s += (tot[e] + 255) & ~255; }
        if (F.blk == 0) { int* te = (int*)(A->ws + WS_MISC + MI_TILEE); int tl = 0; for (int e = 0; e < 32; ++e) { const int n = (tot[e] + 255) >> 8; for (int k = 0; k < n; ++k) te[tl++] = e; } te[MAXTILES] = tl; } }
    __syncthreads();
    if (F.tid < 32) { int run = pst[F.tid] + pre[F.tid]; for (int a = 0; a < 128; ++a) if (ids[a] == F.tid) dst[a] = run++; }
    __syncthreads();
    if (F.tid < 64) { const int t = F.blk * 64 + F.tid; ((i32x2*)(A->ws + WS_MISC + MI_DEST))[t] = (i32x2){dst[2 * F.tid], dst[2 * F.tid + 1]};
        const f32x2 w = ((const f32x2*)(A->ws + WS_MISC + MI_ROUTE_W))[t]; float* rw = (float*)(A->ws + WS_MISC + MI_ROWW); rw[dst[2 * F.tid]] = w.x; rw[dst[2 * F.tid + 1]] = w.y; }
    const bf16* H = (const bf16*)(A->ws + WS_H); bf16* XB = (bf16*)(A->ws + WS_XB);
    for (int a = (F.tid >> 8); a < 128; a += 2) { const int t = F.blk * 64 + (a >> 1), c = (F.tid & 255) * 8;
        *(GAS v4u*)(XB + (size_t)dst[a] * D + c) = *(const GAS v4u*)(H + (size_t)t * D + c); }
    __syncthreads();
}
DI void phase_ln3(KArgs A, const Frame& F, int l, float* xout) {
    LAS float* ms = (LAS float*)(F.lds + RING_OFF);
    const bool next = (l + 1 < DEPTH);
    stage_mod(A, ms, l, 5, 1.f, F.tid);
    if (next) { stage_mod(A, ms + 4096, l + 1, 1, 1.f, F.tid); stage_mod(A, ms + 8192, l + 1, 0, 0.f, F.tid); }
    __syncthreads();
    const int gw = F.blk * NWAVES + F.wave, NGW = F.G * NWAVES;
    const float* Z = (const float*)(A->ws + WS_Z); const bf16* YR = (const bf16*)(A->ws + WS_YR); bf16* H = (bf16*)(A->ws + WS_H);
    const float* lg = A->in[I_LNG] + (size_t)(l * 2 + 1) * D; const float* lb = A->in[I_LNB] + (size_t)(l * 2 + 1) * D;
    for (int row = gw; row < T; row += NGW) { const int b = row >> 13;
        const i32x2 d = ((const i32x2*)(A->ws + WS_MISC + MI_DEST))[row];
        const GAS f32x4* zr = (const GAS f32x4*)(Z + (size_t)row * D) + F.lane; f32x4 v[8];
        const GAS v2u* y0 = (const GAS v2u*)(YR + (size_t)d.x * D) + F.lane; const GAS v2u* y1 = (const GAS v2u*)(YR + (size_t)d.y * D) + F.lane;
#pragma unroll
        for (int j = 0; j < 8; ++j) { const int c = 4 * (F.lane + 64 * j); const v2u a = y0[64 * j], q = y1[64 * j]; const f32x4 gt = *(const LAS f32x4*)(ms + b * 2048 + c);
            const f32x4 ym = {bf_lo(a.x) + bf_lo(q.x), bf_hi(a.x) + bf_hi(q.x), bf_lo(a.y) + bf_lo(q.y), bf_hi(a.y) + bf_hi(q.y)};
            v[j] = zr[64 * j] * ALPHA + gt * ym; }
        float mean, rstd; row_stats(v, mean, rstd);
        GAS f32x4* xo = (GAS f32x4*)(xout + (size_t)row * D) + F.lane;
#pragma unroll
        for (int j = 0; j < 8; ++j) { const int c = 4 * (F.lane + 64 * j); v[j] = (v[j] - mean) * rstd * *(const GAS f32x4*)(lg + c) + *(const GAS f32x4*)(lb + c); xo[64 * j] = v[j]; }
        if (next) ada_store(v, ms + 4096 + b * 2048, ms + 8192 + b * 2048, H + (size_t)row * D, nullptr, F.lane); }
    __syncthreads();
}

constexpr int NPH = 14;
#ifdef ONLY_PHASE
#define IN(k) ((((k) % NPH) == ONLY_PHASE) && lo <= (k) && (k) < hi)
#else
#define IN(k) (lo <= (k) && (k) < hi)
#endif
#ifndef REPMASK
#define REPMASK 0
#endif
#ifndef BARREP
#define BARREP 1
#endif
#define REP4A 1
#define REP4B 1
#define NREP(k) (1 + ((REPMASK >> (k)) & 1))
#define SEAM(k) do { if (IN(k) && IN((k) + 1)) { for (int br_ = 0; br_ < BARREP; ++br_) xcd_barrier(bar); } } while (0)
template <int l> DI void run_layer(KArgs A0, LAS unsigned char* lds, const XcdBarrier& bar, const int lo, const int hi) {
    KArgs A = A0; Frame F;
    {
        constexpr int p0 = l * NPH;

        for (int rep_ = 0; rep_ < NREP(0); ++rep_) { A = launder(A0); F = mkframe(lds); if (IN(p0 + 0) && l == 0) phase_wprep_a(A, F, l, F.blk * NWAVES + F.wave, F.G * NWAVES);
        } SEAM(p0 + 0);
        for (int rep_ = 0; rep_ < NREP(1); ++rep_) { A = launder(A0); F = mkframe(lds); if (IN(p0 + 1) && l == 0) phase_ln_in(A, F, l);
        } SEAM(p0 + 1);
        for (int rep_ = 0; rep_ < NREP(2); ++rep_) { A = launder(A0); F = mkframe(lds); if (IN(p0 + 2)) { pg8::Gemm g{(const bf16*)(A->ws + WS_H), (const bf16*)(A->ws + ws_win(l)), D}; pg8::StaticOrder S; S.init(T, NINP, F.G, F.blk);
            EpiP E{(bf16*)(A->ws + WS_P), NINP}; pg8::gemm_phase<EpiP, pg8::StaticOrder, true, true>(F.lds + RING_OFF, g, S, E); }
        } SEAM(p0 + 2);
        for (int rep_ = 0; rep_ < NREP(3); ++rep_) { A = launder(A0); F = mkframe(lds); if (IN(p0 + 3)) { rwkv_prep_part(A, F, l, 0, F.G); s5_pass<false>(A, F, l, 0, F.G); }
        } SEAM(p0 + 3);
        for (int rep_ = 0; rep_ < NREP(4); ++rep_) { A = launder(A0); F = mkframe(lds); if (IN(p0 + 4)) {
            if (F.blk < 8) s5_carry(A, F, l, 0); else attn_part(A, F, l, 8, F.G - 8, 0, 248); }
        } SEAM(p0 + 4);
        for (int rep_ = 0; rep_ < NREP(5); ++rep_) { A = launder(A0); F = mkframe(lds); if (IN(p0 + 5)) {
            if (F.blk < 64) { for (int r4_ = 0; r4_ < REP4A; ++r4_) rwkv_scan(A, F); }
            else { s5_pass<true>(A, F, l, 64, F.G - 64); conv_part(A, F, l, 64, F.G - 64); __syncthreads(); attn_part(A, F, l, 64, F.G - 64, 248, 256); __syncthreads();
                for (int r4_ = 0; r4_ < REP4B; ++r4_) phase_wprep_b(A, F, l, 64 * NWAVES, (F.G - 64) * NWAVES);
                if (l + 1 < DEPTH) phase_wprep_a(A, F, l + 1, (F.blk - 64) * NWAVES + F.wave, (F.G - 64) * NWAVES); } }
        } SEAM(p0 + 5);
        for (int rep_ = 0; rep_ < NREP(6); ++rep_) { A = launder(A0); F = mkframe(lds); if (IN(p0 + 6)) {
            if (F.blk < 128) { pg8::Gemm g{(const bf16*)(A->ws + WS_YS), (const bf16*)(A->ws + WS_GLU), 512}; pg8::StaticOrder S; S.init(T, 512, 128, F.blk);
                EpiGlu E{(const bf16*)(A->ws + WS_YS), (bf16*)(A->ws + WS_YCAT), A->in[I_GLUB] + l * GW}; pg8::gemm_phase<EpiGlu, pg8::StaticOrder, true, true>(F.lds + RING_OFF, g, S, E); }
            else rwkv_post_part(A, F, l, 128, F.G - 128); }
        } SEAM(p0 + 6);
        for (int rep_ = 0; rep_ < NREP(7); ++rep_) { A = launder(A0); F = mkframe(lds); if (IN(p0 + 7)) { LAS float* g1p = (LAS float*)(F.lds + XTRA_OFF); stage_mod(A, g1p, l, 2, 1.f, F.tid); __syncthreads();
            pg8::Gemm g{(const bf16*)(A->ws + WS_YCAT), (const bf16*)(A->ws + WS_WOUT), D}; pg8::StaticOrder S; S.init(T, D, F.G, F.blk);
            const float* xin = (l == 0) ? A->in[I_X] : (const float*)A->out; EpiZ E{xin, (float*)(A->ws + WS_Z), g1p}; pg8::gemm_phase<EpiZ, pg8::StaticOrder, true, true>(F.lds + RING_OFF, g, S, E); }
        } SEAM(p0 + 7);
        for (int rep_ = 0; rep_ < NREP(8); ++rep_) { A = launder(A0); F = mkframe(lds); if (IN(p0 + 8)) phase_ln2(A, F, l);
        } SEAM(p0 + 8);
        for (int rep_ = 0; rep_ < NREP(9); ++rep_) { A = launder(A0); F = mkframe(lds); if (IN(p0 + 9)) phase_router(A, F, l);
        } SEAM(p0 + 9);
        for (int rep_ = 0; rep_ < NREP(10); ++rep_) { A = launder(A0); F = mkframe(lds); if (IN(p0 + 10)) phase_dispatch(A, F);
        } SEAM(p0 + 10);
        for (int rep_ = 0; rep_ < NREP(11); ++rep_) { A = launder(A0); F = mkframe(lds); if (IN(p0 + 11)) { const int* te = (const int*)(A->ws + WS_MISC + MI_TILEE); pg8::Gemm g{(const bf16*)(A->ws + WS_XB), (const bf16*)(A->ws + WS_W13), D};
            pg8::GroupedOrder S{te[MAXTILES], 4, F.G, F.blk, te}; EpiMoeA E{(bf16*)(A->ws + WS_HMID)}; pg8::gemm_phase<EpiMoeA, pg8::GroupedOrder, true, true>(F.lds + RING_OFF, g, S, E); }
        } SEAM(p0 + 11);
        for (int rep_ = 0; rep_ < NREP(12); ++rep_) { A = launder(A0); F = mkframe(lds); if (IN(p0 + 12)) { const int* te = (const int*)(A->ws + WS_MISC + MI_TILEE); pg8::Gemm g{(const bf16*)(A->ws + WS_HMID), (const bf16*)(A->ws + WS_W2), DEXP};
            pg8::GroupedOrder S{te[MAXTILES], 8, F.G, F.blk, te}; EpiMoeB E{(bf16*)(A->ws + WS_YR), (const float*)(A->ws + WS_MISC + MI_ROWW)}; pg8::gemm_phase<EpiMoeB, pg8::GroupedOrder, true, true>(F.lds + RING_OFF, g, S, E); }
        } SEAM(p0 + 12);
        for (int rep_ = 0; rep_ < NREP(13); ++rep_) { A = launder(A0); F = mkframe(lds); if (IN(p0 + 13)) phase_ln3(A, F, l, A->out);
        } SEAM(p0 + 13);
    }
}
__global__ void __launch_bounds__(NT, 2) hybrid_fwd(Args Aval) {
    KArgs A0 = (KArgs)__builtin_amdgcn_kernarg_segment_ptr(); KArgs A = A0;
    extern __shared__ __attribute__((aligned(16))) unsigned char lds[];
    Frame F;
    F.lds = (LAS unsigned char*)lds;
    F.tid = threadIdx.x; F.lane = F.tid & 63; F.wave = __builtin_amdgcn_readfirstlane(F.tid >> 6);
    F.G = gridDim.x; F.blk = blockIdx.x;
    volatile LAS unsigned* MISC = (volatile LAS unsigned*)(F.lds + MISC_OFF);
    for (int u = F.tid; u < 1024 / 4; u += NT) ((LAS unsigned*)(F.lds + LDSCTL_OFF))[u] = 0u;
    __syncthreads();
    XcdBarrier bar = xcd_barrier_post((unsigned*)(A->ws + WS_CTL) + CW_BAR, MISC + 8);
    const int lo = A->ph_lo, hi = A->ph_hi;
    run_layer<0>(A0, (LAS unsigned char*)lds, bar, lo, hi);
    run_layer<1>(A0, (LAS unsigned char*)lds, bar, lo, hi);
}

#ifndef N_LAUNCH_MODE
#define N_LAUNCH_MODE 1
#endif
extern "C" void kernel_launch(void* const* d_in, const int* in_sizes, int n_in, void* d_out, int out_size, void* d_ws, size_t ws_size, hipStream_t stream) {
    static int grid = 0;
    if (grid == 0) {
        if (n_in != 39 || out_size != T * D || ws_size < WS_END) { fprintf(stderr, "kernel_launch: unexpected shapes (n_in %d, out %d, ws %zu)\n", n_in, out_size, ws_size); grid = -1; return; }
        int dev = 0, cus = 0, per_cu = 0;
        if (hipGetDevice(&dev) != hipSuccess || hipDeviceGetAttribute(&cus, hipDeviceAttributeMultiprocessorCount, dev) != hipSuccess) { grid = -1; return; }
        if (hipFuncSetAttribute((const void*)hybrid_fwd, hipFuncAttributeMaxDynamicSharedMemorySize, LDS_BYTES) != hipSuccess) { fprintf(stderr, "kernel_launch: hipFuncSetAttribute failed\n"); grid = -1; return; }
        if (hipOccupancyMaxActiveBlocksPerMultiprocessor(&per_cu, (const void*)hybrid_fwd, NT, LDS_BYTES) != hipSuccess || per_cu < 1) fprintf(stderr, "kernel_launch: occupancy query says %d\n", per_cu);
        (void)hipGetLastError();
        grid = cus;
        if (grid != 256) { fprintf(stderr, "kernel_launch: %d CUs; this kernel is built for 256\n", grid); grid = -1; return; }
    }
    if (grid < 0) return;
    Args a{};
    for (int i = 0; i < 39; ++i) a.in[i] = (const float*)d_in[i];
    a.out = (float*)d_out; a.ws = (unsigned char*)d_ws;
#if N_LAUNCH_MODE == 1
    (void)hipMemsetAsync((char*)d_ws + WS_CTL, 0, CTL_ZERO_BYTES, stream);
    a.ph_lo = 0; a.ph_hi = DEPTH * NPH;
    hipLaunchKernelGGL(hybrid_fwd, dim3(grid), dim3(NT), LDS_BYTES, stream, a);
#else
    for (int ph = 0; ph < DEPTH * NPH; ++ph) {
        if (ph == 1 * NPH + 1) continue;
        (void)hipMemsetAsync((char*)d_ws + WS_CTL, 0, CTL_ZERO_BYTES, stream);
        a.ph_lo = ph; a.ph_hi = ph + 1;
        hipLaunchKernelGGL(hybrid_fwd, dim3(grid), dim3(NT), LDS_BYTES, stream, a);
    }
#endif
}
```

Before: 4.083 ms.

## Replace sequential RWKV-7 scan with chunked WY-form parallel scan using MFMA

Replaces the 64-block sequential RWKV-7 time-mixing scan with a three-stage chunked algorithm: per-64-token chunk intra-chunk matrices built with MFMA and a triangular solve (stage 1), a short inter-chunk state carry (stage 2), and per-chunk output (stage 3). This spreads the recurrence over many more waves and moves most of the work onto matrix cores. It also stores most RWKV prep arrays as bf16, switches wave_sum to DPP plus readlane, and processes two rows per iteration in the LayerNorm phases. The cost is a new 225 MiB workspace region, an extra phase with its own grid barrier, and bf16 rounding in the scan inputs and chunk intermediates, which may change numerical accuracy.

```diff
diff --git a/kernel.hip b/kernel.hip
--- a/kernel.hip
+++ b/kernel.hip
@@ -192,7 +192,8 @@
 constexpr size_t WS_S5X = 914 * MiB;
 constexpr size_t WS_WIN2 = 918 * MiB;
 constexpr size_t WS_LORA2 = 937 * MiB, WS_S5C2 = 938 * MiB;
-constexpr size_t WS_END = 939 * MiB;
+constexpr size_t WS_CK = 939 * MiB;
+constexpr size_t WS_END = 1164 * MiB;
 constexpr size_t WS_XB = WS_P;
 constexpr size_t WS_YR = WS_P;
 constexpr size_t WS_HLO = WS_RW;
@@ -241,11 +242,10 @@
 DI float siluf_(float x) { return x / (1.f + __expf(-x)); }
 DI float tanhf_(float x) { const float e = __expf(-2.f * fabsf(x)); const float t = (1.f - e) / (1.f + e); return x < 0.f ? -t : t; }
 DI float gelu_tanh(float x) { const float u = 0.7978845608028654f * (x + 0.044715f * x * x * x); return 0.5f * x * (1.f + tanhf_(u)); }
-DI float wave_sum(float v) {
-#pragma unroll
-    for (int o = 1; o < 64; o <<= 1) v += __shfl_xor(v, o);
-    return v;
-}
+template <int CTRL> DI float dppf(float x) { return __builtin_bit_cast(float, __builtin_amdgcn_update_dpp(0, __builtin_bit_cast(int, x), CTRL, 0xF, 0xF, true)); }
+DI float allsum16(float x) { x += dppf<0xB1>(x); x += dppf<0x4E>(x); x += dppf<0x141>(x); x += dppf<0x140>(x); return x; }
+DI float rdlane(float x, int l) { return __builtin_bit_cast(float, __builtin_amdgcn_readlane(__builtin_bit_cast(int, x), l)); }
+DI float wave_sum(float v) { v = allsum16(v); return (rdlane(v, 0) + rdlane(v, 16)) + (rdlane(v, 32) + rdlane(v, 48)); }
 DI bf16x8 as_frag(v4u v) { return __builtin_bit_cast(bf16x8, v); }
 #define MFMA16(a, b, c) __builtin_amdgcn_mfma_f32_16x16x32_bf16((a), (b), (c), 0, 0, 0)
 
@@ -452,11 +452,13 @@
     __syncthreads();
     const int gw = F.blk * NWAVES + F.wave, NGW = F.G * NWAVES;
     const float* x = A->in[I_X]; bf16* H = (bf16*)(A->ws + WS_H);
-    for (int row = gw; row < T; row += NGW) { const int b = row >> 13;
-        const GAS f32x4* xr = (const GAS f32x4*)(x + (size_t)row * D) + F.lane; f32x4 v[8];
-#pragma unroll
-        for (int j = 0; j < 8; ++j) v[j] = xr[64 * j];
-        ada_store(v, ms + b * 2048, ms + 4096 + b * 2048, H + (size_t)row * D, nullptr, F.lane); }
+    for (int row0 = gw; row0 < T; row0 += 2 * NGW) { f32x4 v[2][8];
+#pragma unroll
+        for (int r = 0; r < 2; ++r) { const GAS f32x4* xr = (const GAS f32x4*)(x + (size_t)(row0 + r * NGW) * D) + F.lane;
+#pragma unroll
+            for (int j = 0; j < 8; ++j) v[r][j] = xr[64 * j]; }
+#pragma unroll
+        for (int r = 0; r < 2; ++r) { const int row = row0 + r * NGW, b = row >> 13; ada_store(v[r], ms + b * 2048, ms + 4096 + b * 2048, H + (size_t)row * D, nullptr, F.lane); } }
     __syncthreads();
 }
 
@@ -699,8 +701,10 @@
                 o_al[i] = -kn; o_be[i] = be; o_de[i] = de; o_wr[i] = de * r4[i]; o_kp[i] = kpv; o_v[i] = v4[i]; o_g[i] = ag[i];
                 br += be * r4[i]; kr += kpv * r4[i]; rkr += r4[i] * kpv * rkw[i]; }
             const size_t o = (size_t)t * GW + c;
-            *(GAS f32x4*)(RW + 0 * RWB + o) = o_al; *(GAS f32x4*)(RW + 1 * RWB + o) = o_de; *(GAS f32x4*)(RW + 2 * RWB + o) = o_wr; *(GAS f32x4*)(RW + 3 * RWB + o) = o_kp;
-            *(GAS f32x4*)(RW + 4 * RWB + o) = o_be; *(GAS f32x4*)(RW + 5 * RWB + o) = o_v; *(GAS f32x4*)(RW + 6 * RWB + o) = o_g; }
+            *(GAS f32x4*)(RW + 1 * RWB + o) = o_de;
+#define RW_ST16(k_, v_) *(GAS v2u*)((bf16*)(RW + (k_) * RWB) + o) = (v2u){cvt_pk_bf16((v_)[0], (v_)[1]), cvt_pk_bf16((v_)[2], (v_)[3])}
+            RW_ST16(0, o_al); RW_ST16(2, o_wr); RW_ST16(3, o_kp); RW_ST16(4, o_be); RW_ST16(5, o_v); RW_ST16(6, o_g); }
+#undef RW_ST16
         br += __shfl_xor(br, 16); br += __shfl_xor(br, 32); kr += __shfl_xor(kr, 16); kr += __shfl_xor(kr, 32); rkr += __shfl_xor(rkr, 16); rkr += __shfl_xor(rkr, 32);
         if (fq == 0) SC[(size_t)t * 8 + h] = (f32x4){br, kr, rkr, 0.f};
     }
@@ -771,12 +775,10 @@
         for (int k = 0; k < 8; ++k) { X0[(size_t)(c0 + k) * 64] = (f32x2){xr, xi}; const float nr = lam.z * xr - lam.w * xi + e[k].x, ni = lam.z * xi + lam.w * xr + e[k].y; xr = nr; xi = ni; } }
 }
 
-template <int CTRL> DI float dppf(float x) { return __builtin_bit_cast(float, __builtin_amdgcn_update_dpp(0, __builtin_bit_cast(int, x), CTRL, 0xF, 0xF, true)); }
-DI float allsum16(float x) { x += dppf<0xB1>(x); x += dppf<0x4E>(x); x += dppf<0x141>(x); x += dppf<0x140>(x); return x; }
 constexpr int SCH = 32;
 constexpr int SB_VEC = 5 * SCH * 64 * 4, SB_V = SCH * 16 * 4, SB_SC = SCH * 8, SB_BYTES = SB_VEC + SB_V + SB_SC;
-DI void rwkv_scan(KArgs A, const Frame& F) {
-    const int bh = F.blk >> 2, q = F.blk & 3, b = bh >> 3, h = bh & 7;
+DI void rwkv_scan(KArgs A, const Frame& F, int blk_) {
+    const int bh = blk_ >> 2, q = blk_ & 3, b = bh >> 3, h = bh & 7;
     const float* RW = (const float*)(A->ws + WS_RW); const f32x4* SC = (const f32x4*)(A->ws + WS_RWSC); float* Yo = (float*)(A->ws + WS_RW) + 7 * RWB;
     const int lane = F.lane, w = F.wave;
     const bool loader = (w >= 4); const int lt = F.tid - 256;
@@ -784,14 +786,18 @@
     f32x2 sa = {0.f, 0.f}, sb = {0.f, 0.f};
     constexpr int NCH = SEQ / SCH;
 #define SCAN_LOAD(c_) do { const size_t tb_ = (size_t)b * SEQ + (size_t)(c_) * SCH; \
-        _Pragma("unroll") for (int i = 0; i < 10; ++i) { const int idx = lt + 256 * i, arr = idx >> 9, rem = idx & 511, row = rem >> 4, c4 = rem & 15; \
-            rv[i] = *(const GAS f32x4*)(RW + (size_t)arr * RWB + (tb_ + row) * GW + 64 * h + 4 * c4); } \
-        if (lt < 128) { const int row = lt >> 2, c4 = lt & 3; rvv = *(const GAS f32x4*)(RW + 5 * RWB + (tb_ + row) * GW + 64 * h + 16 * q + 4 * c4); } \
-        else if (lt < 128 + SCH) { rsc = SC[(tb_ + (lt - 128)) * 8 + h]; } } while (0)
+        _Pragma("unroll") for (int i = 0; i < 4; ++i) { const int idx = lt + 256 * i, ai = idx >> 8, arr = ai + (ai > 0), rem = idx & 255, row = rem >> 3, c8 = rem & 7; \
+            rvh[i] = *(const GAS v4u*)((const bf16*)(RW + (size_t)arr * RWB) + (tb_ + row) * GW + 64 * h + 8 * c8); } \
+        _Pragma("unroll") for (int i = 0; i < 2; ++i) { const int idx = lt + 256 * i, row = idx >> 4, c4 = idx & 15; rvd[i] = *(const GAS f32x4*)(RW + 1 * RWB + (tb_ + row) * GW + 64 * h + 4 * c4); } \
+        if (lt < 64) { const int row = lt >> 1, c8 = lt & 1; rvv = *(const GAS v4u*)((const bf16*)(RW + 5 * RWB) + (tb_ + row) * GW + 64 * h + 16 * q + 8 * c8); } \
+        else if (lt >= 128 && lt < 128 + SCH) { rsc = SC[(tb_ + (lt - 128)) * 8 + h]; } } while (0)
+#define SCAN_UNPK(d_, u_) do { *(LAS f32x4*)(d_) = (f32x4){bf_lo((u_).x), bf_hi((u_).x), bf_lo((u_).y), bf_hi((u_).y)}; *(LAS f32x4*)((d_) + 16) = (f32x4){bf_lo((u_).z), bf_hi((u_).z), bf_lo((u_).w), bf_hi((u_).w)}; } while (0)
 #define SCAN_STORE(buf_) do { LAS unsigned char* base_ = F.lds + RING_OFF + (buf_) * SB_BYTES; \
-        _Pragma("unroll") for (int i = 0; i < 10; ++i) { const int idx = lt + 256 * i; *(LAS f32x4*)(base_ + idx * 16) = rv[i]; } \
-        if (lt < 128) *(LAS f32x4*)(base_ + SB_VEC + lt * 16) = rvv; \
-        else if (lt < 128 + SCH) *(LAS f32x2*)(base_ + SB_VEC + SB_V + (lt - 128) * 8) = (f32x2){rsc.x, rsc.y}; } while (0)
+        _Pragma("unroll") for (int i = 0; i < 4; ++i) { const int idx = lt + 256 * i, ai = idx >> 8, arr = ai + (ai > 0), rem = idx & 255, row = rem >> 3, c8 = rem & 7; \
+            SCAN_UNPK(base_ + ((arr * SCH + row) * 64 + 8 * c8) * 4, rvh[i]); } \
+        _Pragma("unroll") for (int i = 0; i < 2; ++i) { const int idx = lt + 256 * i; *(LAS f32x4*)(base_ + (1 * SCH * 64) * 4 + idx * 16) = rvd[i]; } \
+        if (lt < 64) { SCAN_UNPK(base_ + SB_VEC + lt * 32, rvv); } \
+        else if (lt >= 128 && lt < 128 + SCH) *(LAS f32x2*)(base_ + SB_VEC + SB_V + (lt - 128) * 8) = (f32x2){rsc.x, rsc.y}; } while (0)
 #define SCAN_LD(P_, t_) do { const LAS unsigned char* p_ = base + (t_) * 256 + 16 * kq; \
         P_##al = *(const LAS f32x4*)(p_); P_##de = *(const LAS f32x4*)(p_ + 1 * SCH * 256); P_##wr = *(const LAS f32x4*)(p_ + 2 * SCH * 256); \
         P_##kp = *(const LAS f32x4*)(p_ + 3 * SCH * 256); P_##be = *(const LAS f32x4*)(p_ + 4 * SCH * 256); \
@@ -802,12 +808,12 @@
         sa = sa * (f32x2){P_##de.x, P_##de.y} + (f32x2){P_##kp.x, P_##kp.y} * P_##vt + (f32x2){P_##be.x, P_##be.y} * pa; \
         sb = sb * (f32x2){P_##de.z, P_##de.w} + (f32x2){P_##kp.z, P_##kp.w} * P_##vt + (f32x2){P_##be.z, P_##be.w} * pa; \
         const float y_ = py + pa * P_##sc.x + P_##vt * P_##sc.y; ysel = (kq == ((t_) & 15)) ? y_ : ysel; } while (0)
-    if (loader) { f32x4 rv[10], rvv = {0.f, 0.f, 0.f, 0.f}, rsc = rvv; SCAN_LOAD(0); SCAN_STORE(0); }
+    if (loader) { v4u rvh[4], rvv = {0u, 0u, 0u, 0u}; f32x4 rvd[2], rsc = {0.f, 0.f, 0.f, 0.f}; SCAN_LOAD(0); SCAN_STORE(0); }
     __syncthreads();
 #pragma unroll 1
     for (int c = 0; c < NCH; ++c) {
         if (loader) {
-            if (c + 1 < NCH) { f32x4 rv[10], rvv = {0.f, 0.f, 0.f, 0.f}, rsc = rvv; SCAN_LOAD(c + 1); SCAN_STORE((c + 1) & 1); }
+            if (c + 1 < NCH) { v4u rvh[4], rvv = {0u, 0u, 0u, 0u}; f32x4 rvd[2], rsc = {0.f, 0.f, 0.f, 0.f}; SCAN_LOAD(c + 1); SCAN_STORE((c + 1) & 1); }
         } else {
             const LAS unsigned char* base = F.lds + RING_OFF + (c & 1) * SB_BYTES;
             const size_t tb = (size_t)b * SEQ + (size_t)c * SCH;
@@ -829,13 +835,230 @@
 #undef SCAN_LD
 #undef SCAN_STEP
 }
+#define CKEN 7
+#define CK_SEL_MASK 0
+#define CK_SEL_VAL 0
+#ifndef CHUNK_Y_TO_Z
+#define CHUNK_Y_TO_Z 0
+#endif
+constexpr int CK_BT = 0, CK_KT = 8192, CK_RT = 16384, CK_VT = 24576  , CK_WT = 32768  , CK_U0T = 40960  , CK_S0 = 49152  ,
+              CK_MTH = 57344, CK_MTL = 65536  , CK_GT = 73728  ,
+              CK_BTT = 90112  , CK_KTT = 98304  , CK_WTT = 106496  , CK_PC = 114688  , CK_STRIDE = 114944;
+typedef __bf16 bf2_t __attribute__((ext_vector_type(2)));
+DI unsigned cvt_pk_safe(float lo, float hi) { const bf2_t r = __builtin_convertvector((f32x2){lo, hi}, bf2_t); return __builtin_bit_cast(unsigned, r); }
+DI unsigned short bfbits(float x) { return (unsigned short)(cvt_pk_safe(x, 0.f) & 0xffffu); }
+DI v4u ld16(const unsigned char* p) { return *(const GAS v4u*)p; }
+DI v2u ld8(const unsigned char* p) { return *(const GAS v2u*)p; }
+DI float ldfc(const float* p) { return *p; }
+#define CK_SYNC() do { asm volatile("s_waitcnt vmcnt(0)" ::: "memory"); __builtin_amdgcn_fence(__ATOMIC_ACQUIRE, "agent"); asm volatile("s_waitcnt vmcnt(0)" ::: "memory"); } while (0)
+
+DI void rwkv_chunk_stage1(KArgs A, const Frame& F, int item, LAS float* xs) {
+    const int b = item >> 10, h = (item >> 7) & 7, c = item & 127, lane = F.lane, fr = lane & 15, fq = lane >> 4;
+    const size_t t0 = (size_t)b * SEQ + 64 * c;
+    const float* RW = (const float*)(A->ws + WS_RW);
+    unsigned char* ck = A->ws + WS_CK + (size_t)item * CK_STRIDE;
+    float* atf = (float*)(A->ws + WS_RW) + (size_t)(item >> 10) * 2 * RWB + RWB / 2 + (size_t)(item & 1023) * 4096;
+    const float* dec = RW + 1 * RWB + t0 * GW + 64 * h + lane;
+    const bf16* pal = (const bf16*)(RW + 0 * RWB) + t0 * GW + 64 * h + lane; const bf16* pwr = (const bf16*)(RW + 2 * RWB) + t0 * GW + 64 * h + lane;
+    const bf16* pkp = (const bf16*)(RW + 3 * RWB) + t0 * GW + 64 * h + lane; const bf16* pbe = (const bf16*)(RW + 4 * RWB) + t0 * GW + 64 * h + lane;
+    const bf16* pvv = (const bf16*)(RW + 5 * RWB) + t0 * GW + 64 * h + lane;
+    unsigned btp[32], ktp[32];
+    float P = 1.f;
+    {
+        unsigned short* oAT = (unsigned short*)(ck + CK_S0) + lane; unsigned short* oBT = (unsigned short*)(ck + CK_BT) + lane; unsigned short* oKT = (unsigned short*)(ck + CK_KT) + lane; unsigned short* oRT = (unsigned short*)(ck + CK_RT) + lane;
+        float pb = 0.f, pk = 0.f;
+#pragma unroll
+        for (int t = 0; t < 64; ++t) {
+            const float d = dec[(size_t)t * GW], al = bf1(pal[(size_t)t * GW]), wr = bf1(pwr[(size_t)t * GW]), kp = bf1(pkp[(size_t)t * GW]), be = bf1(pbe[(size_t)t * GW]);
+            const float Pm = P; P *= d; const float Pi = 1.f / P;
+            const float at = al * Pm, bt = be * Pi, kt = kp * Pi, rt = wr * Pm;
+            atf[t * 64 + lane] = at;
+            oAT[t * 64] = bfbits(at); oBT[t * 64] = bfbits(bt); oKT[t * 64] = bfbits(kt); oRT[t * 64] = bfbits(rt);
+            if (t & 1) { btp[t >> 1] = cvt_pk_safe(pb, bt); ktp[t >> 1] = cvt_pk_safe(pk, kt); } else { pb = bt; pk = kt; }
+            if ((t & 15) == 15) __builtin_amdgcn_sched_barrier(0);
+        }
+        *(GAS float*)((float*)(ck + CK_PC) + lane) = P;
+#pragma unroll
+        for (int q = 0; q < 8; ++q) { *(GAS v4u*)(ck + CK_BTT + lane * 128 + 16 * q) = (v4u){btp[4 * q], btp[4 * q + 1], btp[4 * q + 2], btp[4 * q + 3]};
+            *(GAS v4u*)(ck + CK_KTT + lane * 128 + 16 * q) = (v4u){ktp[4 * q], ktp[4 * q + 1], ktp[4 * q + 2], ktp[4 * q + 3]}; }
+    }
+    __builtin_amdgcn_sched_barrier(0);
+    {
+#pragma unroll
+        for (int q = 0; q < 8; ++q) { unsigned w[4];
+#pragma unroll
+            for (int e = 0; e < 4; ++e) w[e] = (unsigned)pvv[(size_t)(8 * q + 2 * e) * GW] | ((unsigned)pvv[(size_t)(8 * q + 2 * e + 1) * GW] << 16);
+            *(GAS v4u*)(ck + CK_VT + lane * 128 + 16 * q) = (v4u){w[0], w[1], w[2], w[3]}; }
+    }
+    CK_SYNC();
+#pragma unroll 1
+    for (int tt = 0; tt < 4; ++tt) {
+        const bf16x8 fa0 = as_frag(ld16(ck + CK_S0 + (16 * tt + fr) * 128 + 16 * fq)), fa1 = as_frag(ld16(ck + CK_S0 + (16 * tt + fr) * 128 + 64 + 16 * fq));
+        f32x4 aak[4];
+#pragma unroll
+        for (int tj = 0; tj < 4; ++tj) { aak[tj] = (f32x4){0.f, 0.f, 0.f, 0.f};
+            if (tj <= tt) {
+                const unsigned char* rb = ck + CK_BT + (16 * tj + fr) * 128 + 16 * fq; const unsigned char* rk = ck + CK_KT + (16 * tj + fr) * 128 + 16 * fq;
+                f32x4 dab = {0.f, 0.f, 0.f, 0.f}, dak = dab;
+                dab = MFMA16(as_frag(ld16(rb)), fa0, dab); dab = MFMA16(as_frag(ld16(rb + 64)), fa1, dab);
+                dak = MFMA16(as_frag(ld16(rk)), fa0, dak); dak = MFMA16(as_frag(ld16(rk + 64)), fa1, dak);
+                if (tj == tt) {
+#pragma unroll
+                    for (int i = 0; i < 4; ++i) { const bool keep = (4 * fq + i) < fr; dab[i] = keep ? dab[i] : 0.f; dak[i] = keep ? dak[i] : 0.f; } }
+                *(LAS f32x4*)(xs + (16 * tt + fr) * 64 + 16 * tj + 4 * fq) = dab;
+                aak[tj] = dak; } }
+        f32x4 ru[4] = {{0.f, 0.f, 0.f, 0.f}, {0.f, 0.f, 0.f, 0.f}, {0.f, 0.f, 0.f, 0.f}, {0.f, 0.f, 0.f, 0.f}};
+#pragma unroll
+        for (int s = 0; s < 2; ++s) { if (2 * s <= tt) {
+            v4u pf; pf.x = cvt_pk_safe(aak[2 * s][0], aak[2 * s][1]); pf.y = cvt_pk_safe(aak[2 * s][2], aak[2 * s][3]); pf.z = cvt_pk_safe(aak[2 * s + 1][0], aak[2 * s + 1][1]); pf.w = cvt_pk_safe(aak[2 * s + 1][2], aak[2 * s + 1][3]);
+#pragma unroll
+            for (int tv = 0; tv < 4; ++tv) { const unsigned char* rv = ck + CK_VT + (16 * tv + fr) * 128 + 64 * s + 8 * fq; const v2u va = ld8(rv), vb = ld8(rv + 32);
+                ru[tv] = MFMA16(as_frag((v4u){va.x, va.y, vb.x, vb.y}), as_frag(pf), ru[tv]); } } }
+#pragma unroll
+        for (int tv = 0; tv < 4; ++tv) *(GAS f32x4*)(ck + CK_MTH + ((16 * tt + fr) * 64 + 16 * tv + 4 * fq) * 4) = ru[tv];
+    }
+    CK_SYNC(); LDS_WAIT();
+#define CK_SOLVE(x_) do { _Pragma("unroll") for (int t = 1; t < 64; ++t) { float acc_ = x_[t]; \
+            _Pragma("unroll") for (int jb = 0; jb < t; jb += 4) { const f32x4 a4 = *(const LAS f32x4*)(xs + t * 64 + jb); \
+                acc_ += a4.x * x_[jb]; if (jb + 1 < t) acc_ += a4.y * x_[jb + 1]; if (jb + 2 < t) acc_ += a4.z * x_[jb + 2]; if (jb + 3 < t) acc_ += a4.w * x_[jb + 3]; } \
+            x_[t] = acc_; } } while (0)
+    {
+        float xw[64];
+#pragma unroll
+        for (int t = 0; t < 64; ++t) xw[t] = ldfc(atf + t * 64 + lane);
+        CK_SOLVE(xw);
+        unsigned short* oWT = (unsigned short*)(ck + CK_WT) + lane;
+#pragma unroll
+        for (int t = 0; t < 64; ++t) oWT[t * 64] = bfbits(xw[t]);
+#pragma unroll
+        for (int q = 0; q < 8; ++q) *(GAS v4u*)(ck + CK_WTT + lane * 128 + 16 * q) = (v4u){cvt_pk_safe(xw[8 * q], xw[8 * q + 1]), cvt_pk_safe(xw[8 * q + 2], xw[8 * q + 3]), cvt_pk_safe(xw[8 * q + 4], xw[8 * q + 5]), cvt_pk_safe(xw[8 * q + 6], xw[8 * q + 7])};
+    }
+    __builtin_amdgcn_sched_barrier(0);
+    {
+        float xu[64]; const float* ru = (const float*)(ck + CK_MTH) + lane;
+#pragma unroll
+        for (int t = 0; t < 64; ++t) xu[t] = ldfc(ru + t * 64);
+        CK_SOLVE(xu);
+#pragma unroll
+        for (int q = 0; q < 8; ++q) *(GAS v4u*)(ck + CK_U0T + lane * 128 + 16 * q) = (v4u){cvt_pk_safe(xu[8 * q], xu[8 * q + 1]), cvt_pk_safe(xu[8 * q + 2], xu[8 * q + 3]), cvt_pk_safe(xu[8 * q + 4], xu[8 * q + 5]), cvt_pk_safe(xu[8 * q + 6], xu[8 * q + 7])};
+    }
+#undef CK_SOLVE
+    CK_SYNC();
+    const float* pc = (const float*)(ck + CK_PC);
+#pragma unroll 1
+    for (int t2 = 0; t2 < 4; ++t2) {
+        const bf16x8 fb0 = as_frag(ld16(ck + CK_BTT + (16 * t2 + fr) * 128 + 16 * fq)), fb1 = as_frag(ld16(ck + CK_BTT + (16 * t2 + fr) * 128 + 64 + 16 * fq));
+        const float pck = ldfc(pc + 16 * t2 + fr);
+        unsigned hw[4][2];
+#pragma unroll
+        for (int t1 = 0; t1 < 4; ++t1) { const unsigned char* rw = ck + CK_WTT + (16 * t1 + fr) * 128 + 16 * fq;
+            f32x4 d = {0.f, 0.f, 0.f, 0.f}; d = MFMA16(as_frag(ld16(rw)), fb0, d); d = MFMA16(as_frag(ld16(rw + 64)), fb1, d);
+            float m[4];
+#pragma unroll
+            for (int i = 0; i < 4; ++i) { m[i] = (d[i] + ((t1 == t2 && 4 * fq + i == fr) ? 1.f : 0.f)) * pck; }
+            hw[t1][0] = cvt_pk_safe(m[0], m[1]); hw[t1][1] = cvt_pk_safe(m[2], m[3]); }
+#pragma unroll
+        for (int sx = 0; sx < 2; ++sx) *(GAS v4u*)(ck + CK_MTH + ((t2 * 2 + sx) * 64 + lane) * 16) = (v4u){hw[2 * sx][0], hw[2 * sx][1], hw[2 * sx + 1][0], hw[2 * sx + 1][1]}; }
+#pragma unroll 1
+    for (int tv = 0; tv < 4; ++tv) {
+        const unsigned char* ru = ck + CK_U0T + (16 * tv + fr) * 128 + 16 * fq; const unsigned char* rv = ck + CK_VT + (16 * tv + fr) * 128 + 16 * fq;
+        const bf16x8 fu0 = as_frag(ld16(ru)), fu1 = as_frag(ld16(ru + 64)), fv0 = as_frag(ld16(rv)), fv1 = as_frag(ld16(rv + 64));
+#pragma unroll
+        for (int t2 = 0; t2 < 4; ++t2) { const unsigned char* rb = ck + CK_BTT + (16 * t2 + fr) * 128 + 16 * fq; const unsigned char* rk = ck + CK_KTT + (16 * t2 + fr) * 128 + 16 * fq;
+            f32x4 d = {0.f, 0.f, 0.f, 0.f};
+            d = MFMA16(as_frag(ld16(rb)), fu0, d); d = MFMA16(as_frag(ld16(rb + 64)), fu1, d); d = MFMA16(as_frag(ld16(rk)), fv0, d); d = MFMA16(as_frag(ld16(rk + 64)), fv1, d);
+            const f32x4 pr = *(const GAS f32x4*)(pc + 16 * t2 + 4 * fq);
+            *(GAS f32x4*)(ck + CK_GT + ((tv * 4 + t2) * 64 + lane) * 16) = d * pr; } }
+}
+DI void rwkv_chunk_stage2(KArgs A, const Frame& F, int bh, int vt) {
+    const int lane = F.lane, fr = lane & 15, fq = lane >> 4;
+    f32x4 acc[4] = {{0.f, 0.f, 0.f, 0.f}, {0.f, 0.f, 0.f, 0.f}, {0.f, 0.f, 0.f, 0.f}, {0.f, 0.f, 0.f, 0.f}};
+    unsigned char* ck0 = A->ws + WS_CK + (size_t)(bh * 128) * CK_STRIDE;
+    const unsigned voff = (unsigned)lane * 16u;
+#define S2_GLD(d_, sb_, imm_) asm volatile("global_load_dwordx4 %0, %1, %2 offset:" #imm_ : "=&v"(d_) : "v"(voff), "s"(sb_) : "memory")
+#define S2_LOAD(P_, c_) do { const unsigned char* ck_ = ck0 + (size_t)(c_) * CK_STRIDE; const unsigned char* sg = ck_ + CK_GT + vt * 4096; const unsigned char* sm0 = ck_ + CK_MTH; const unsigned char* sm1 = ck_ + CK_MTH + 4096; \
+        S2_GLD(P_##g[0], sg, 0); S2_GLD(P_##g[1], sg, 1024); S2_GLD(P_##g[2], sg, 2048); S2_GLD(P_##g[3], sg, 3072); \
+        S2_GLD(P_##m[0][0], sm0, 0); S2_GLD(P_##m[0][1], sm0, 1024); S2_GLD(P_##m[1][0], sm0, 2048); S2_GLD(P_##m[1][1], sm0, 3072); \
+        S2_GLD(P_##m[2][0], sm1, 0); S2_GLD(P_##m[2][1], sm1, 1024); S2_GLD(P_##m[3][0], sm1, 2048); S2_GLD(P_##m[3][1], sm1, 3072); } while (0)
+#define S2_WAIT(P_, N_) do { asm volatile("s_waitcnt vmcnt(" #N_ ")" : "+v"(P_##g[0]), "+v"(P_##g[1]), "+v"(P_##g[2]), "+v"(P_##g[3]), "+v"(P_##m[0][0]), "+v"(P_##m[0][1]), "+v"(P_##m[1][0]), "+v"(P_##m[1][1]), \
+        "+v"(P_##m[2][0]), "+v"(P_##m[2][1]), "+v"(P_##m[3][0]), "+v"(P_##m[3][1]) :: "memory"); } while (0)
+#define S2_STEP(P_, c_) do { unsigned char* ck_ = ck0 + (size_t)(c_) * CK_STRIDE; v4u sh[2]; \
+        _Pragma("unroll") for (int s = 0; s < 2; ++s) { \
+            const unsigned a0 = cvt_pk_safe(acc[2 * s][0], acc[2 * s][1]), a1 = cvt_pk_safe(acc[2 * s][2], acc[2 * s][3]), b0 = cvt_pk_safe(acc[2 * s + 1][0], acc[2 * s + 1][1]), b1 = cvt_pk_safe(acc[2 * s + 1][2], acc[2 * s + 1][3]); \
+            sh[s] = (v4u){a0, a1, b0, b1}; \
+            *(GAS v2u*)(ck_ + CK_S0 + (16 * vt + fr) * 128 + (32 * s + 4 * fq) * 2) = (v2u){a0, a1}; \
+            *(GAS v2u*)(ck_ + CK_S0 + (16 * vt + fr) * 128 + (32 * s + 16 + 4 * fq) * 2) = (v2u){b0, b1}; } \
+        _Pragma("unroll") for (int t2 = 0; t2 < 4; ++t2) { f32x4 d = P_##g[t2]; \
+            d = MFMA16(as_frag(P_##m[t2][0]), as_frag(sh[0]), d); d = MFMA16(as_frag(P_##m[t2][1]), as_frag(sh[1]), d); acc[t2] = d; } } while (0)
+    f32x4 Ag[4], Bg[4], Cg[4]; v4u Am[4][2], Bm[4][2], Cm[4][2];
+    S2_LOAD(A, 0); S2_LOAD(B, 1); S2_LOAD(C, 2);
+#pragma unroll 1
+    for (int c = 0; c < 126; c += 3) {
+        S2_WAIT(A, 24); S2_STEP(A, c); S2_LOAD(A, c + 3);
+        S2_WAIT(B, 28); S2_STEP(B, c + 1); if (c + 4 < 128) S2_LOAD(B, c + 4);
+        S2_WAIT(C, 32); S2_STEP(C, c + 2); if (c + 5 < 128) S2_LOAD(C, c + 5);
+    }
+    S2_WAIT(A, 0); S2_STEP(A, 126); S2_WAIT(B, 0); S2_STEP(B, 127);
+#undef S2_GLD
+#undef S2_LOAD
+#undef S2_WAIT
+#undef S2_STEP
+}
+DI void rwkv_chunk_stage3(KArgs A, const Frame& F, int item) {
+    const int b = item >> 10, h = (item >> 7) & 7, c = item & 127, lane = F.lane, fr = lane & 15, fq = lane >> 4;
+    const size_t t0 = (size_t)b * SEQ + 64 * c;
+    const unsigned char* ck = A->ws + WS_CK + (size_t)item * CK_STRIDE;
+    float* Yo = (CHUNK_Y_TO_Z ? (float*)(A->ws + WS_Z) : (float*)(A->ws + WS_RW) + 7 * RWB) + t0 * GW + 64 * h;
+    bf16x8 s0f[4][2], uf[4][2];
+#pragma unroll
+    for (int tv = 0; tv < 4; ++tv) { const unsigned char* rs = ck + CK_S0 + (16 * tv + fr) * 128 + 16 * fq; s0f[tv][0] = as_frag(ld16(rs)); s0f[tv][1] = as_frag(ld16(rs + 64)); }
+#pragma unroll
+    for (int tv = 0; tv < 4; ++tv) { f32x4 u[4];
+#pragma unroll
+        for (int tt = 0; tt < 4; ++tt) { const unsigned char* rw = ck + CK_WT + (16 * tt + fr) * 128 + 16 * fq;
+            f32x4 d = {0.f, 0.f, 0.f, 0.f}; d = MFMA16(as_frag(ld16(rw)), s0f[tv][0], d); d = MFMA16(as_frag(ld16(rw + 64)), s0f[tv][1], d);
+            const v2u u0 = ld8(ck + CK_U0T + (16 * tv + fr) * 128 + (16 * tt + 4 * fq) * 2);
+            u[tt] = d + (f32x4){bf_lo(u0.x), bf_hi(u0.x), bf_lo(u0.y), bf_hi(u0.y)}; }
+#pragma unroll
+        for (int s = 0; s < 2; ++s) uf[tv][s] = as_frag((v4u){cvt_pk_safe(u[2 * s][0], u[2 * s][1]), cvt_pk_safe(u[2 * s][2], u[2 * s][3]), cvt_pk_safe(u[2 * s + 1][0], u[2 * s + 1][1]), cvt_pk_safe(u[2 * s + 1][2], u[2 * s + 1][3])}); }
+#pragma unroll 1
+    for (int tt = 0; tt < 4; ++tt) {
+        const unsigned char* rr = ck + CK_RT + (16 * tt + fr) * 128 + 16 * fq; const bf16x8 fr0 = as_frag(ld16(rr)), fr1 = as_frag(ld16(rr + 64));
+        f32x4 arb[4], ark[4];
+#pragma unroll
+        for (int tj = 0; tj < 4; ++tj) { arb[tj] = (f32x4){0.f, 0.f, 0.f, 0.f}; ark[tj] = arb[tj];
+            if (tj <= tt) { const unsigned char* rb = ck + CK_BT + (16 * tj + fr) * 128 + 16 * fq; const unsigned char* rk = ck + CK_KT + (16 * tj + fr) * 128 + 16 * fq;
+                f32x4 db = {0.f, 0.f, 0.f, 0.f}, dk = db;
+                db = MFMA16(as_frag(ld16(rb)), fr0, db); db = MFMA16(as_frag(ld16(rb + 64)), fr1, db); dk = MFMA16(as_frag(ld16(rk)), fr0, dk); dk = MFMA16(as_frag(ld16(rk + 64)), fr1, dk);
+                if (tj == tt) {
+#pragma unroll
+                    for (int i = 0; i < 4; ++i) { const bool keep = (4 * fq + i) <= fr; db[i] = keep ? db[i] : 0.f; dk[i] = keep ? dk[i] : 0.f; } }
+                arb[tj] = db; ark[tj] = dk; } }
+        f32x4 y[4] = {{0.f, 0.f, 0.f, 0.f}, {0.f, 0.f, 0.f, 0.f}, {0.f, 0.f, 0.f, 0.f}, {0.f, 0.f, 0.f, 0.f}};
+#pragma unroll
+        for (int s = 0; s < 2; ++s) { if (2 * s <= tt) {
+            const bf16x8 fb = as_frag((v4u){cvt_pk_safe(arb[2 * s][0], arb[2 * s][1]), cvt_pk_safe(arb[2 * s][2], arb[2 * s][3]), cvt_pk_safe(arb[2 * s + 1][0], arb[2 * s + 1][1]), cvt_pk_safe(arb[2 * s + 1][2], arb[2 * s + 1][3])});
+            const bf16x8 fk = as_frag((v4u){cvt_pk_safe(ark[2 * s][0], ark[2 * s][1]), cvt_pk_safe(ark[2 * s][2], ark[2 * s][3]), cvt_pk_safe(ark[2 * s + 1][0], ark[2 * s + 1][1]), cvt_pk_safe(ark[2 * s + 1][2], ark[2 * s + 1][3])});
+#pragma unroll
+            for (int tv = 0; tv < 4; ++tv) { const unsigned char* rv = ck + CK_VT + (16 * tv + fr) * 128 + 64 * s + 8 * fq; const v2u va = ld8(rv), vb = ld8(rv + 32);
+                y[tv] = MFMA16(fb, uf[tv][s], y[tv]); y[tv] = MFMA16(fk, as_frag((v4u){va.x, va.y, vb.x, vb.y}), y[tv]); } } }
+#pragma unroll
+        for (int tv = 0; tv < 4; ++tv) { y[tv] = MFMA16(fr0, s0f[tv][0], y[tv]); y[tv] = MFMA16(fr1, s0f[tv][1], y[tv]);
+#pragma unroll
+            for (int i = 0; i < 4; ++i) Yo[(size_t)(16 * tt + 4 * fq + i) * GW + 16 * tv + fr] = y[tv][i]; }
+    }
+}
+
 DI void rwkv_post_part(KArgs A, const Frame& F, int l, int blk0, int nblk) {
     const float* RW = (const float*)(A->ws + WS_RW); const f32x4* SC = (const f32x4*)(A->ws + WS_RWSC); bf16* Y = (bf16*)(A->ws + WS_YCAT);
     const int gw = (F.blk - blk0) * NWAVES + F.wave, NGW = nblk * NWAVES, c = 8 * F.lane, h = F.lane >> 3;
     const f32x4 g0 = *(const GAS f32x4*)(A->in[I_GNG] + l * GW + c), g1 = *(const GAS f32x4*)(A->in[I_GNG] + l * GW + c + 4), b0 = *(const GAS f32x4*)(A->in[I_GNB] + l * GW + c), b1 = *(const GAS f32x4*)(A->in[I_GNB] + l * GW + c + 4);
     for (int t = gw; t < T; t += NGW) { const size_t o = (size_t)t * GW + c;
-        const f32x4 y0 = *(const GAS f32x4*)(RW + 7 * RWB + o), y1 = *(const GAS f32x4*)(RW + 7 * RWB + o + 4), v0 = *(const GAS f32x4*)(RW + 5 * RWB + o), v1 = *(const GAS f32x4*)(RW + 5 * RWB + o + 4),
-                    q0 = *(const GAS f32x4*)(RW + 6 * RWB + o), q1 = *(const GAS f32x4*)(RW + 6 * RWB + o + 4);
+        const float* ysrc = (CK_SEL_MASK && ((((t & (SEQ - 1)) >> 6) & CK_SEL_MASK) == CK_SEL_VAL)) ? (const float*)(A->ws + WS_Z) : RW + 7 * RWB;
+        const f32x4 y0 = *(const GAS f32x4*)(ysrc + o), y1 = *(const GAS f32x4*)(ysrc + o + 4);
+        const v4u vv8 = *(const GAS v4u*)((const bf16*)(RW + 5 * RWB) + o), gg8 = *(const GAS v4u*)((const bf16*)(RW + 6 * RWB) + o);
+        const f32x4 v0 = {bf_lo(vv8.x), bf_hi(vv8.x), bf_lo(vv8.y), bf_hi(vv8.y)}, v1 = {bf_lo(vv8.z), bf_hi(vv8.z), bf_lo(vv8.w), bf_hi(vv8.w)},
+                    q0 = {bf_lo(gg8.x), bf_hi(gg8.x), bf_lo(gg8.y), bf_hi(gg8.y)}, q1 = {bf_lo(gg8.z), bf_hi(gg8.z), bf_lo(gg8.w), bf_hi(gg8.w)};
         const float rkr = SC[(size_t)t * 8 + h].z;
         float s = (y0.x + y0.y) + (y0.z + y0.w) + (y1.x + y1.y) + (y1.z + y1.w);
         s += __shfl_xor(s, 1); s += __shfl_xor(s, 2); s += __shfl_xor(s, 4);
@@ -852,18 +1075,21 @@
     if (l + 1 < DEPTH) mod_finalize(A, F, l + 1);
     LAS float* ms = (LAS float*)(F.lds + RING_OFF);
     stage_mod(A, ms + 4096, l, 3, 0.f, F.tid); stage_mod(A, ms, l, 4, 1.f, F.tid);
+    for (int i = F.tid; i < D; i += NT) { ms[8192 + i] = A->in[I_LNG][(size_t)(l * 2 + 0) * D + i]; ms[8192 + D + i] = A->in[I_LNB][(size_t)(l * 2 + 0) * D + i]; }
     __syncthreads();
     const int gw = F.blk * NWAVES + F.wave, NGW = F.G * NWAVES;
-    float* Z = (float*)(A->ws + WS_Z); bf16* H = (bf16*)(A->ws + WS_H); bf16* HL = (bf16*)(A->ws + WS_HLO);
-    const float* lg = A->in[I_LNG] + (size_t)(l * 2 + 0) * D; const float* lb = A->in[I_LNB] + (size_t)(l * 2 + 0) * D;
-    for (int row = gw; row < T; row += NGW) { const int b = row >> 13;
-        GAS f32x4* zr = (GAS f32x4*)(Z + (size_t)row * D) + F.lane; f32x4 v[8];
-#pragma unroll
-        for (int j = 0; j < 8; ++j) v[j] = zr[64 * j];
-        float mean, rstd; row_stats(v, mean, rstd);
-#pragma unroll
-        for (int j = 0; j < 8; ++j) { const int c = 4 * (F.lane + 64 * j); v[j] = (v[j] - mean) * rstd * *(const GAS f32x4*)(lg + c) + *(const GAS f32x4*)(lb + c); zr[64 * j] = v[j]; }
-        ada_store(v, ms + b * 2048, ms + 4096 + b * 2048, H + (size_t)row * D, nullptr, F.lane); }
+    float* Z = (float*)(A->ws + WS_Z); bf16* H = (bf16*)(A->ws + WS_H);
+    for (int row0 = gw; row0 < T; row0 += 2 * NGW) { f32x4 v[2][8];
+#pragma unroll
+        for (int r = 0; r < 2; ++r) { const GAS f32x4* zr = (const GAS f32x4*)(Z + (size_t)(row0 + r * NGW) * D) + F.lane;
+#pragma unroll
+            for (int j = 0; j < 8; ++j) v[r][j] = zr[64 * j]; }
+#pragma unroll
+        for (int r = 0; r < 2; ++r) { const int row = row0 + r * NGW, b = row >> 13; GAS f32x4* zr = (GAS f32x4*)(Z + (size_t)row * D) + F.lane;
+            float mean, rstd; row_stats(v[r], mean, rstd);
+#pragma unroll
+            for (int j = 0; j < 8; ++j) { const int c = 4 * (F.lane + 64 * j); v[r][j] = (v[r][j] - mean) * rstd * *(const LAS f32x4*)(ms + 8192 + c) + *(const LAS f32x4*)(ms + 8192 + D + c); zr[64 * j] = v[r][j]; }
+            ada_store(v[r], ms + b * 2048, ms + 4096 + b * 2048, H + (size_t)row * D, nullptr, F.lane); } }
     __syncthreads();
 }
 DI void phase_router(KArgs A, const Frame& F, int l) {
@@ -940,27 +1166,38 @@
     const bool next = (l + 1 < DEPTH);
     stage_mod(A, ms, l, 5, 1.f, F.tid);
     if (next) { stage_mod(A, ms + 4096, l + 1, 1, 1.f, F.tid); stage_mod(A, ms + 8192, l + 1, 0, 0.f, F.tid); }
+    for (int i = F.tid; i < D; i += NT) { ms[12288 + i] = A->in[I_LNG][(size_t)(l * 2 + 1) * D + i]; ms[12288 + D + i] = A->in[I_LNB][(size_t)(l * 2 + 1) * D + i]; }
     __syncthreads();
     const int gw = F.blk * NWAVES + F.wave, NGW = F.G * NWAVES;
     const float* Z = (const float*)(A->ws + WS_Z); const bf16* YR = (const bf16*)(A->ws + WS_YR); bf16* H = (bf16*)(A->ws + WS_H);
-    const float* lg = A->in[I_LNG] + (size_t)(l * 2 + 1) * D; const float* lb = A->in[I_LNB] + (size_t)(l * 2 + 1) * D;
-    for (int row = gw; row < T; row += NGW) { const int b = row >> 13;
-        const i32x2 d = ((const i32x2*)(A->ws + WS_MISC + MI_DEST))[row];
-        const GAS f32x4* zr = (const GAS f32x4*)(Z + (size_t)row * D) + F.lane; f32x4 v[8];
-        const GAS v2u* y0 = (const GAS v2u*)(YR + (size_t)d.x * D) + F.lane; const GAS v2u* y1 = (const GAS v2u*)(YR + (size_t)d.y * D) + F.lane;
-#pragma unroll
-        for (int j = 0; j < 8; ++j) { const int c = 4 * (F.lane + 64 * j); const v2u a = y0[64 * j], q = y1[64 * j]; const f32x4 gt = *(const LAS f32x4*)(ms + b * 2048 + c);
-            const f32x4 ym = {bf_lo(a.x) + bf_lo(q.x), bf_hi(a.x) + bf_hi(q.x), bf_lo(a.y) + bf_lo(q.y), bf_hi(a.y) + bf_hi(q.y)};
-            v[j] = zr[64 * j] * ALPHA + gt * ym; }
-        float mean, rstd; row_stats(v, mean, rstd);
-        GAS f32x4* xo = (GAS f32x4*)(xout + (size_t)row * D) + F.lane;
-#pragma unroll
-        for (int j = 0; j < 8; ++j) { const int c = 4 * (F.lane + 64 * j); v[j] = (v[j] - mean) * rstd * *(const GAS f32x4*)(lg + c) + *(const GAS f32x4*)(lb + c); xo[64 * j] = v[j]; }
-        if (next) ada_store(v, ms + 4096 + b * 2048, ms + 8192 + b * 2048, H + (size_t)row * D, nullptr, F.lane); }
-    __syncthreads();
-}
-
-constexpr int NPH = 14;
+    const i32x2* dest = (const i32x2*)(A->ws + WS_MISC + MI_DEST);
+    for (int row0 = gw; row0 < T; row0 += 2 * NGW) { f32x4 v[2][8];
+        const i32x2 d0 = dest[row0], d1 = dest[row0 + NGW];
+#pragma unroll
+        for (int r = 0; r < 2; ++r) { const GAS f32x4* zr = (const GAS f32x4*)(Z + (size_t)(row0 + r * NGW) * D) + F.lane;
+#pragma unroll
+            for (int j = 0; j < 8; ++j) v[r][j] = zr[64 * j]; }
+#pragma unroll
+        for (int r = 0; r < 2; ++r) { const int row = row0 + r * NGW, b = row >> 13; const i32x2 d = r ? d1 : d0;
+            const GAS v2u* y0 = (const GAS v2u*)(YR + (size_t)d.x * D) + F.lane; const GAS v2u* y1 = (const GAS v2u*)(YR + (size_t)d.y * D) + F.lane;
+            v2u ya[8], yb[8];
+#pragma unroll
+            for (int j = 0; j < 8; ++j) { ya[j] = y0[64 * j]; yb[j] = y1[64 * j]; }
+            __builtin_amdgcn_sched_barrier(0);
+#pragma unroll
+            for (int j = 0; j < 8; ++j) { const int c = 4 * (F.lane + 64 * j); const v2u a = ya[j], q = yb[j]; const f32x4 gt = *(const LAS f32x4*)(ms + b * 2048 + c);
+                const f32x4 ym = {bf_lo(a.x) + bf_lo(q.x), bf_hi(a.x) + bf_hi(q.x), bf_lo(a.y) + bf_lo(q.y), bf_hi(a.y) + bf_hi(q.y)};
+                v[r][j] = v[r][j] * ALPHA + gt * ym; }
+            float mean, rstd; row_stats(v[r], mean, rstd);
+            GAS f32x4* xo = (GAS f32x4*)(xout + (size_t)row * D) + F.lane;
+#pragma unroll
+            for (int j = 0; j < 8; ++j) { const int c = 4 * (F.lane + 64 * j); v[r][j] = (v[r][j] - mean) * rstd * *(const LAS f32x4*)(ms + 12288 + c) + *(const LAS f32x4*)(ms + 12288 + D + c); xo[64 * j] = v[r][j]; }
+            if (next) ada_store(v[r], ms + 4096 + b * 2048, ms + 8192 + b * 2048, H + (size_t)row * D, nullptr, F.lane);
+            __builtin_amdgcn_sched_barrier(0); } }
+    __syncthreads();
+}
+
+constexpr int NPH = 15;
 #ifdef ONLY_PHASE
 #define IN(k) ((((k) % NPH) == ONLY_PHASE) && lo <= (k) && (k) < hi)
 #else
@@ -991,37 +1228,43 @@
         for (int rep_ = 0; rep_ < NREP(3); ++rep_) { A = launder(A0); F = mkframe(lds); if (IN(p0 + 3)) { rwkv_prep_part(A, F, l, 0, F.G); s5_pass<false>(A, F, l, 0, F.G); }
         } SEAM(p0 + 3);
         for (int rep_ = 0; rep_ < NREP(4); ++rep_) { A = launder(A0); F = mkframe(lds); if (IN(p0 + 4)) {
-            if (F.blk < 8) s5_carry(A, F, l, 0); else attn_part(A, F, l, 8, F.G - 8, 0, 248); }
+            if (F.blk < 8) s5_carry(A, F, l, 0);
+            attn_part(A, F, l, 0, F.G, 0, 256);
+            __syncthreads();
+            { const int item = F.blk * NWAVES + F.wave; if (CKEN & 1) if (item < 2048) rwkv_chunk_stage1(A, F, item, (LAS float*)(F.lds + RING_OFF + F.wave * 16384)); } }
         } SEAM(p0 + 4);
         for (int rep_ = 0; rep_ < NREP(5); ++rep_) { A = launder(A0); F = mkframe(lds); if (IN(p0 + 5)) {
-            if (F.blk < 64) { for (int r4_ = 0; r4_ < REP4A; ++r4_) rwkv_scan(A, F); }
-            else { s5_pass<true>(A, F, l, 64, F.G - 64); conv_part(A, F, l, 64, F.G - 64); __syncthreads(); attn_part(A, F, l, 64, F.G - 64, 248, 256); __syncthreads();
-                for (int r4_ = 0; r4_ < REP4B; ++r4_) phase_wprep_b(A, F, l, 64 * NWAVES, (F.G - 64) * NWAVES);
-                if (l + 1 < DEPTH) phase_wprep_a(A, F, l + 1, (F.blk - 64) * NWAVES + F.wave, (F.G - 64) * NWAVES); } }
+            if (F.blk < 8) { const int i = F.blk * NWAVES + F.wave; if (CKEN & 2) rwkv_chunk_stage2(A, F, i >> 2, i & 3); }
+            else if (CHUNK_Y_TO_Z && F.blk < 72) rwkv_scan(A, F, F.blk - 8);
+            else { constexpr int B0 = CHUNK_Y_TO_Z ? 72 : 8; s5_pass<true>(A, F, l, B0, F.G - B0); conv_part(A, F, l, B0, F.G - B0); __syncthreads();
+                for (int r4_ = 0; r4_ < REP4B; ++r4_) phase_wprep_b(A, F, l, B0 * NWAVES, (F.G - B0) * NWAVES);
+                if (l + 1 < DEPTH) phase_wprep_a(A, F, l + 1, (F.blk - B0) * NWAVES + F.wave, (F.G - B0) * NWAVES); } }
         } SEAM(p0 + 5);
         for (int rep_ = 0; rep_ < NREP(6); ++rep_) { A = launder(A0); F = mkframe(lds); if (IN(p0 + 6)) {
             if (F.blk < 128) { pg8::Gemm g{(const bf16*)(A->ws + WS_YS), (const bf16*)(A->ws + WS_GLU), 512}; pg8::StaticOrder S; S.init(T, 512, 128, F.blk);
                 EpiGlu E{(const bf16*)(A->ws + WS_YS), (bf16*)(A->ws + WS_YCAT), A->in[I_GLUB] + l * GW}; pg8::gemm_phase<EpiGlu, pg8::StaticOrder, true, true>(F.lds + RING_OFF, g, S, E); }
-            else rwkv_post_part(A, F, l, 128, F.G - 128); }
+            else { for (int item = (F.blk - 128) * NWAVES + F.wave; item < 2048; item += (F.G - 128) * NWAVES) if (CKEN & 4) rwkv_chunk_stage3(A, F, item); } }
         } SEAM(p0 + 6);
-        for (int rep_ = 0; rep_ < NREP(7); ++rep_) { A = launder(A0); F = mkframe(lds); if (IN(p0 + 7)) { LAS float* g1p = (LAS float*)(F.lds + XTRA_OFF); stage_mod(A, g1p, l, 2, 1.f, F.tid); __syncthreads();
+        for (int rep_ = 0; rep_ < NREP(7); ++rep_) { A = launder(A0); F = mkframe(lds); if (IN(p0 + 7)) rwkv_post_part(A, F, l, 0, F.G);
+        } SEAM(p0 + 7);
+        for (int rep_ = 0; rep_ < NREP(8); ++rep_) { A = launder(A0); F = mkframe(lds); if (IN(p0 + 8)) { LAS float* g1p = (LAS float*)(F.lds + XTRA_OFF); stage_mod(A, g1p, l, 2, 1.f, F.tid); __syncthreads();
             pg8::Gemm g{(const bf16*)(A->ws + WS_YCAT), (const bf16*)(A->ws + WS_WOUT), D}; pg8::StaticOrder S; S.init(T, D, F.G, F.blk);
             const float* xin = (l == 0) ? A->in[I_X] : (const float*)A->out; EpiZ E{xin, (float*)(A->ws + WS_Z), g1p}; pg8::gemm_phase<EpiZ, pg8::StaticOrder, true, true>(F.lds + RING_OFF, g, S, E); }
-        } SEAM(p0 + 7);
-        for (int rep_ = 0; rep_ < NREP(8); ++rep_) { A = launder(A0); F = mkframe(lds); if (IN(p0 + 8)) phase_ln2(A, F, l);
         } SEAM(p0 + 8);
-        for (int rep_ = 0; rep_ < NREP(9); ++rep_) { A = launder(A0); F = mkframe(lds); if (IN(p0 + 9)) phase_router(A, F, l);
+        for (int rep_ = 0; rep_ < NREP(9); ++rep_) { A = launder(A0); F = mkframe(lds); if (IN(p0 + 9)) phase_ln2(A, F, l);
         } SEAM(p0 + 9);
-        for (int rep_ = 0; rep_ < NREP(10); ++rep_) { A = launder(A0); F = mkframe(lds); if (IN(p0 + 10)) phase_dispatch(A, F);
+        for (int rep_ = 0; rep_ < NREP(10); ++rep_) { A = launder(A0); F = mkframe(lds); if (IN(p0 + 10)) phase_router(A, F, l);
         } SEAM(p0 + 10);
-        for (int rep_ = 0; rep_ < NREP(11); ++rep_) { A = launder(A0); F = mkframe(lds); if (IN(p0 + 11)) { const int* te = (const int*)(A->ws + WS_MISC + MI_TILEE); pg8::Gemm g{(const bf16*)(A->ws + WS_XB), (const bf16*)(A->ws + WS_W13), D};
+        for (int rep_ = 0; rep_ < NREP(11); ++rep_) { A = launder(A0); F = mkframe(lds); if (IN(p0 + 11)) phase_dispatch(A, F);
+        } SEAM(p0 + 11);
+        for (int rep_ = 0; rep_ < NREP(12); ++rep_) { A = launder(A0); F = mkframe(lds); if (IN(p0 + 12)) { const int* te = (const int*)(A->ws + WS_MISC + MI_TILEE); pg8::Gemm g{(const bf16*)(A->ws + WS_XB), (const bf16*)(A->ws + WS_W13), D};
             pg8::GroupedOrder S{te[MAXTILES], 4, F.G, F.blk, te}; EpiMoeA E{(bf16*)(A->ws + WS_HMID)}; pg8::gemm_phase<EpiMoeA, pg8::GroupedOrder, true, true>(F.lds + RING_OFF, g, S, E); }
-        } SEAM(p0 + 11);
-        for (int rep_ = 0; rep_ < NREP(12); ++rep_) { A = launder(A0); F = mkframe(lds); if (IN(p0 + 12)) { const int* te = (const int*)(A->ws + WS_MISC + MI_TILEE); pg8::Gemm g{(const bf16*)(A->ws + WS_HMID), (const bf16*)(A->ws + WS_W2), DEXP};
+        } SEAM(p0 + 12);
+        for (int rep_ = 0; rep_ < NREP(13); ++rep_) { A = launder(A0); F = mkframe(lds); if (IN(p0 + 13)) { const int* te = (const int*)(A->ws + WS_MISC + MI_TILEE); pg8::Gemm g{(const bf16*)(A->ws + WS_HMID), (const bf16*)(A->ws + WS_W2), DEXP};
             pg8::GroupedOrder S{te[MAXTILES], 8, F.G, F.blk, te}; EpiMoeB E{(bf16*)(A->ws + WS_YR), (const float*)(A->ws + WS_MISC + MI_ROWW)}; pg8::gemm_phase<EpiMoeB, pg8::GroupedOrder, true, true>(F.lds + RING_OFF, g, S, E); }
-        } SEAM(p0 + 12);
-        for (int rep_ = 0; rep_ < NREP(13); ++rep_) { A = launder(A0); F = mkframe(lds); if (IN(p0 + 13)) phase_ln3(A, F, l, A->out);
         } SEAM(p0 + 13);
+        for (int rep_ = 0; rep_ < NREP(14); ++rep_) { A = launder(A0); F = mkframe(lds); if (IN(p0 + 14)) phase_ln3(A, F, l, A->out);
+        } SEAM(p0 + 14);
     }
 }
 __global__ void __launch_bounds__(NT, 2) hybrid_fwd(Args Aval) {
```

Result: faster. 3.946 ms (-3.4%).
